# Kernel optimization log

Measured on AMD Instinct MI355X. Metric: run time of the kernel, lower is better.

## Reference

```python
"""Hybrid bidirectional encoder layer (parallel gated branches + product-key expert retrieval).

Inputs:
  x_prompt (BATCH, SEQ, D_MODEL), x_sample (DEC_BATCH, DEC_SEQ, D_MODEL), plus per-layer weights
  with a leading DEPTH axis (shared by both request groups).
Outputs:
  (y_prompt (BATCH, SEQ, D_MODEL), y_sample (DEC_BATCH, DEC_SEQ, D_MODEL)).

Per layer:
  h = RMSNorm(x); one combined projection h @ w_in -> [q | k | v | glu_a | glu_b | gates]
  branch A: Conformer conv module (GLU -> centred depthwise conv(31) -> LayerNorm -> swish -> pointwise to D_MODEL)
  branch B: dilated sliding-window attention, 3 head groups with (window, dilation) = (128,1),(512,4),(2048,16),
            partial rotary on the first quarter of each head dim; groups combined per head slot by softmax-denominator weights,
            then projected to D_MODEL
  merged = sigmoid(gate_B) * attn + sigmoid(gate_A) * conv; x = x + merged @ w_out
  x = x + PEER(RMSNorm(x))
Final RMSNorm.
"""
import jax, jax.numpy as jnp
from jax import lax
import numpy as np

D_MODEL = 1024
BATCH = 8
SEQ = 8192
DEPTH = 1
DEC_BATCH = 16
DEC_SEQ = 4096

HEAD_DIM = 64
N_GROUPS = 3
HEADS_PER_GROUP = 4
ATTN_WIDTH = N_GROUPS * HEADS_PER_GROUP * HEAD_DIM
ATTN_OUT_WIDTH = HEADS_PER_GROUP * HEAD_DIM
WINDOWS = (128, 512, 2048)
DILATIONS = (1, 4, 16)
ROT_DIM = HEAD_DIM // 4
ROPE_THETA = 500000.0
Q_BLOCK = 128
NEG_INF = -1e30
CONV_WIDTH = 512
CONV_KERNEL = 31
N_BRANCHES = 2
IN_COLS = 3 * ATTN_WIDTH + 2 * CONV_WIDTH + N_BRANCHES * D_MODEL
PEER_HEADS = 8
N_SUBKEYS = 128
N_EXPERTS = N_SUBKEYS * N_SUBKEYS
PEER_KEY_DIM = 256
PEER_TOPK = 16
TOKEN_BLOCK = 128
EPS = 1e-6


def rms_norm(x, g):
    xf = x.astype(jnp.float32)
    y = xf * lax.rsqrt(jnp.mean(xf * xf, axis=-1, keepdims=True) + EPS)
    return (y * g.astype(jnp.float32)).astype(x.dtype)


def partial_rotary(x, pos):
    half = ROT_DIM // 2
    inv = ROPE_THETA ** (-jnp.arange(half, dtype=jnp.float32) * 2.0 / ROT_DIM)
    ang = pos.astype(jnp.float32)[:, None] * inv[None, :]
    cos = jnp.cos(ang)[None, :, None, None, :]
    sin = jnp.sin(ang)[None, :, None, None, :]
    xf = x.astype(jnp.float32)
    x1 = xf[..., :half]
    x2 = xf[..., half:ROT_DIM]
    out = jnp.concatenate([x1 * cos - x2 * sin, x1 * sin + x2 * cos, xf[..., ROT_DIM:]], axis=-1)
    return out.astype(x.dtype)


def dilation_offsets():
    return np.stack([d * np.arange(-(w // (2 * d)), w // (2 * d) + 1)
                     for w, d in zip(WINDOWS, DILATIONS)]).astype(np.int32)


def dilated_attention(q, k, v):
    B, S = q.shape[0], q.shape[1]
    offs = jnp.asarray(dilation_offsets())
    scale = HEAD_DIM ** -0.5
    gather = jax.vmap(lambda t, ix: jnp.take(t, ix, axis=1), in_axes=(2, 0), out_axes=2)

    def block(i):
        start = i * Q_BLOCK
        pos = start + jnp.arange(Q_BLOCK, dtype=jnp.int32)
        idx = pos[None, :, None] + offs[:, None, :]
        valid = (idx >= 0) & (idx < S)
        idxc = jnp.clip(idx, 0, S - 1)
        qb = lax.dynamic_slice_in_dim(q, start, Q_BLOCK, axis=1)
        kb = gather(k, idxc)
        vb = gather(v, idxc)
        s = jnp.einsum('bqghd,bqgjhd->bqghj', qb, kb).astype(jnp.float32) * scale
        mask = jnp.transpose(valid, (1, 0, 2))[None, :, :, None, :]
        s = jnp.where(mask, s, NEG_INF)
        m = jnp.max(s, axis=-1, keepdims=True)
        p = jnp.exp(s - m)
        den = jnp.sum(p, axis=-1)
        o = jnp.einsum('bqghj,bqgjhd->bqghd', p.astype(vb.dtype), vb).astype(jnp.float32) / den[..., None]
        lse = m[..., 0] + jnp.log(den)
        w = jax.nn.softmax(lse, axis=2)
        out = jnp.sum(w[..., None] * o, axis=2)
        return out.astype(q.dtype)

    out = lax.map(block, jnp.arange(S // Q_BLOCK))
    return jnp.transpose(out, (1, 0, 2, 3, 4)).reshape(B, S, ATTN_OUT_WIDTH)


def conv_module(a, b, dw_w, dw_b, ln_g, ln_b, pw_w, pw_b):
    u = a * jax.nn.sigmoid(b)
    u = lax.conv_general_dilated(
        u, dw_w[:, None, :].astype(u.dtype), window_strides=(1,),
        padding=[(CONV_KERNEL // 2, CONV_KERNEL // 2)],
        dimension_numbers=('NWC', 'WIO', 'NWC'),
        feature_group_count=CONV_WIDTH) + dw_b
    uf = u.astype(jnp.float32)
    mu = jnp.mean(uf, axis=-1, keepdims=True)
    var = jnp.mean(jnp.square(uf - mu), axis=-1, keepdims=True)
    un = ((uf - mu) * lax.rsqrt(var + EPS) * ln_g.astype(jnp.float32) + ln_b.astype(jnp.float32)).astype(u.dtype)
    return jax.nn.silu(un) @ pw_w + pw_b


def peer(x, wq, keys, u, v):
    shape = x.shape
    t = x.reshape(-1, D_MODEL)
    n_blocks = t.shape[0] // TOKEN_BLOCK

    def block(xb):
        q = (xb @ wq).reshape(TOKEN_BLOCK, PEER_HEADS, 2, PEER_KEY_DIM // 2)
        s = jnp.einsum('thcd,hckd->thck', q, keys).astype(jnp.float32)
        s_top, i_top = lax.top_k(s, PEER_TOPK)
        cand = (s_top[:, :, 0, :, None] + s_top[:, :, 1, None, :]).reshape(TOKEN_BLOCK, PEER_HEADS, PEER_TOPK * PEER_TOPK)
        cand_id = (i_top[:, :, 0, :, None] * N_SUBKEYS + i_top[:, :, 1, None, :]).reshape(TOKEN_BLOCK, PEER_HEADS, PEER_TOPK * PEER_TOPK)
        best, sel = lax.top_k(cand, PEER_TOPK)
        ids = jnp.take_along_axis(cand_id, sel, axis=-1)
        g = jax.nn.softmax(best, axis=-1)
        u_sel = u[ids]
        v_sel = v[ids]
        act = jax.nn.gelu(jnp.einsum('td,thkd->thk', xb, u_sel).astype(jnp.float32), approximate=False)
        return jnp.einsum('thk,thkd->td', (g * act).astype(xb.dtype), v_sel)

    out = lax.map(block, t.reshape(n_blocks, TOKEN_BLOCK, D_MODEL))
    return out.reshape(shape)


def encoder_layer(x, norm1_g, w_in, b_gate, w_attn_up, conv_dw_w, conv_dw_b, conv_ln_g, conv_ln_b,
                  conv_pw_w, conv_pw_b, w_out, norm2_g, peer_wq, peer_keys, peer_u, peer_v):
    B, S, _ = x.shape
    h = rms_norm(x, norm1_g)
    proj = h @ w_in
    cuts = np.cumsum([ATTN_WIDTH, ATTN_WIDTH, ATTN_WIDTH, CONV_WIDTH, CONV_WIDTH]).tolist()
    q, k, vv, glu_a, glu_b, gates = jnp.split(proj, cuts, axis=-1)
    hs = (B, S, N_GROUPS, HEADS_PER_GROUP, HEAD_DIM)
    pos = jnp.arange(S, dtype=jnp.int32)
    q = partial_rotary(q.reshape(hs), pos)
    k = partial_rotary(k.reshape(hs), pos)
    attn = dilated_attention(q, k, vv.reshape(hs)) @ w_attn_up
    conv = conv_module(glu_a, glu_b, conv_dw_w, conv_dw_b, conv_ln_g, conv_ln_b, conv_pw_w, conv_pw_b)
    g = jax.nn.sigmoid((gates + b_gate).astype(jnp.float32)).astype(x.dtype).reshape(B, S, N_BRANCHES, D_MODEL)
    mixed = g[:, :, 0, :] * attn + g[:, :, 1, :] * conv
    x = x + mixed @ w_out
    x = x + peer(rms_norm(x, norm2_g), peer_wq, peer_keys, peer_u, peer_v)
    return x


def setup_inputs(seed: int = 0) -> dict:
    key = jax.random.key(seed)
    ks = jax.random.split(key, 20)
    f32 = jnp.float32
    nrm = lambda k, shape, s: jax.random.normal(k, shape, f32) * s
    L = DEPTH
    return {
        "x_prompt": nrm(ks[0], (BATCH, SEQ, D_MODEL), 1.0),
        "x_sample": nrm(ks[1], (DEC_BATCH, DEC_SEQ, D_MODEL), 1.0),
        "norm1_g": 1.0 + nrm(ks[2], (L, D_MODEL), 0.02),
        "w_in": nrm(ks[3], (L, D_MODEL, IN_COLS), D_MODEL ** -0.5),
        "b_gate": nrm(ks[4], (L, N_BRANCHES * D_MODEL), 0.02),
        "w_attn_up": nrm(ks[5], (L, ATTN_OUT_WIDTH, D_MODEL), ATTN_OUT_WIDTH ** -0.5),
        "conv_dw_w": nrm(ks[6], (L, CONV_KERNEL, CONV_WIDTH), CONV_KERNEL ** -0.5),
        "conv_dw_b": nrm(ks[7], (L, CONV_WIDTH), 0.02),
        "conv_ln_g": 1.0 + nrm(ks[8], (L, CONV_WIDTH), 0.02),
        "conv_ln_b": nrm(ks[9], (L, CONV_WIDTH), 0.02),
        "conv_pw_w": nrm(ks[10], (L, CONV_WIDTH, D_MODEL), CONV_WIDTH ** -0.5),
        "conv_pw_b": nrm(ks[11], (L, D_MODEL), 0.02),
        "w_out": nrm(ks[12], (L, D_MODEL, D_MODEL), D_MODEL ** -0.5),
        "norm2_g": 1.0 + nrm(ks[13], (L, D_MODEL), 0.02),
        "peer_wq": nrm(ks[14], (L, D_MODEL, PEER_HEADS * PEER_KEY_DIM), D_MODEL ** -0.5),
        "peer_keys": nrm(ks[15], (L, PEER_HEADS, 2, N_SUBKEYS, PEER_KEY_DIM // 2), (PEER_KEY_DIM // 2) ** -0.5),
        "peer_u": nrm(ks[16], (L, N_EXPERTS, D_MODEL), D_MODEL ** -0.5),
        "peer_v": nrm(ks[17], (L, N_EXPERTS, D_MODEL), (PEER_HEADS * PEER_TOPK) ** -0.5),
        "final_g": 1.0 + nrm(ks[18], (D_MODEL,), 0.02),
    }


def reference(x_prompt, x_sample, norm1_g, w_in, b_gate, w_attn_up, conv_dw_w, conv_dw_b, conv_ln_g,
              conv_ln_b, conv_pw_w, conv_pw_b, w_out, norm2_g, peer_wq, peer_keys, peer_u, peer_v, final_g):
    hp = x_prompt
    hsmp = x_sample
    for l in range(DEPTH):
        args = (norm1_g[l], w_in[l], b_gate[l], w_attn_up[l], conv_dw_w[l], conv_dw_b[l], conv_ln_g[l],
                conv_ln_b[l], conv_pw_w[l], conv_pw_b[l], w_out[l], norm2_g[l], peer_wq[l], peer_keys[l],
                peer_u[l], peer_v[l])
        hp = encoder_layer(hp, *args)
        hsmp = encoder_layer(hsmp, *args)
    y_prompt = rms_norm(hp, final_g)
    y_sample = rms_norm(hsmp, final_g)
    return (y_prompt, y_sample)
```

## Files before the change

### kernel.hip

```cpp
#include <hip/hip_runtime.h>
#include <hip/hip_cooperative_groups.h>
#include <cstdio>
#include <cmath>
#include <cstring>
namespace cg = cooperative_groups;

#define DI __device__ __forceinline__
typedef unsigned short bf16_t;
typedef short bf16x8 __attribute__((ext_vector_type(8)));
typedef short s16x4 __attribute__((ext_vector_type(4)));
typedef float f32x16 __attribute__((ext_vector_type(16)));
typedef __bf16 bf16v2 __attribute__((ext_vector_type(2)));
typedef float f32v2 __attribute__((ext_vector_type(2)));
typedef unsigned u32x4 __attribute__((ext_vector_type(4)));
typedef unsigned u32x2 __attribute__((ext_vector_type(2)));
#define MFMA(a, b, c) __builtin_amdgcn_mfma_f32_32x32x16_bf16((a), (b), (c), 0, 0, 0)

constexpr int T_TOK = 131072;
constexpr int DM = 1024;
constexpr int NPANEL = T_TOK / 128;
constexpr int IN_COLS = 5376;
constexpr int N_EXP = 16384;

constexpr size_t OFF_WIN = 0;
constexpr size_t OFF_WUP = OFF_WIN + (size_t)5376 * 1024 * 2;
constexpr size_t OFF_PW = OFF_WUP + (size_t)1024 * 256 * 2;
constexpr size_t OFF_WOUT = OFF_PW + (size_t)1024 * 512 * 2;
constexpr size_t OFF_WQ = OFF_WOUT + (size_t)1024 * 1024 * 2;
constexpr size_t OFF_KEYS = OFF_WQ + (size_t)2048 * 1024 * 2;
constexpr size_t OFF_UB = OFF_KEYS + (size_t)16 * 128 * 128 * 2;
constexpr size_t OFF_VB = OFF_UB + (size_t)N_EXP * 1024 * 2;
constexpr size_t OFF_ROT = OFF_VB + (size_t)N_EXP * 1024 * 2;
constexpr size_t OFF_H = OFF_ROT + (size_t)8192 * 16 * 4;
constexpr size_t OFF_V = OFF_H + (size_t)T_TOK * 1024 * 2;
constexpr size_t OFF_CA = OFF_V + (size_t)T_TOK * 1024 * 2;
constexpr size_t OFF_AOP = OFF_CA + (size_t)T_TOK * 512 * 2;
constexpr size_t OFF_LSE = OFF_AOP + (size_t)T_TOK * 768 * 2;
constexpr size_t OFF_QP = OFF_LSE + (size_t)T_TOK * 12 * 4;
constexpr size_t WS_NEED = OFF_QP + (size_t)512 * 65536;
constexpr size_t OOFF_Q = 0;
constexpr size_t OOFF_K = (size_t)T_TOK * 768 * 2;
constexpr size_t OOFF_U = (size_t)T_TOK * 768 * 4;

#ifndef PSTEPS
#define PSTEPS 31
#endif
constexpr int SMEM_BYTES = 73728 + 512;
constexpr int LDT = 72;
constexpr int LDC = 132;

struct Params {
  const float *x_prompt, *x_sample, *norm1_g, *w_in, *b_gate, *w_attn_up, *conv_dw_w, *conv_dw_b, *conv_ln_g,
      *conv_ln_b, *conv_pw_w, *conv_pw_b, *w_out, *norm2_g, *peer_wq, *peer_keys, *peer_u, *peer_v, *final_g;
  float* out;
  char* ws;
  float if0, if1, if2, if3, if4, if5, if6, if7;
  int phase_lo, phase_hi;
};

DI unsigned pack_bf16(float a, float b) {
  f32v2 v = {a, b};
  return __builtin_bit_cast(unsigned, __builtin_convertvector(v, bf16v2));
}
DI float bf_lo(unsigned u) { return __uint_as_float(u << 16); }
DI float bf_hi(unsigned u) { return __uint_as_float(u & 0xffff0000u); }
DI int crow(int i, int h) { return (i & 3) + 8 * (i >> 2) + 4 * h; }
DI float sigmoidf_(float x) { return 1.0f / (1.0f + __expf(-x)); }
DI const float* xrow_ptr(const Params& p, int t) {
  return t < 65536 ? p.x_prompt + (size_t)t * DM : p.x_sample + (size_t)(t - 65536) * DM;
}
DI float wave_sum(float v) {
#pragma unroll
  for (int o = 32; o >= 1; o >>= 1) v += __shfl_xor(v, o);
  return v;
}
DI unsigned ord_key(float s) {
  unsigned u = __float_as_uint(s);
  return (u & 0x80000000u) ? ~u : (u | 0x80000000u);
}
DI float ord_dec(unsigned k) {
  unsigned b = (k & 0x80000000u) ? (k & 0x7fffffffu) : ~k;
  return __uint_as_float(b);
}
DI int win_colmap(int np) {
  if (np < 2304 || np >= 3328) return np;
  int t = (np - 2304) >> 7, r = (np - 2304) & 127;
  return r < 64 ? 2304 + 64 * t + r : 2816 + 64 * t + (r - 64);
}

DI void gemm_tile(const bf16_t* __restrict__ A, int lda, const bf16_t* __restrict__ B, int ldb, int K,
                  f32x16 (&acc)[2][2], char* smem) {
  const int tid = threadIdx.x, lane = tid & 63, w = tid >> 6, wm = w >> 1, wn = w & 1;
  bf16_t* sA = (bf16_t*)smem;
  bf16_t* sB = sA + 2 * 128 * LDT;
  const int r0 = tid >> 3, c0 = tid & 7;
  const bf16_t* ga = A + (size_t)r0 * lda + c0 * 8;
  const bf16_t* gb = B + (size_t)r0 * ldb + c0 * 8;
  u32x4 ra[4], rb[4];
#pragma unroll
  for (int i = 0; i < 4; ++i) {
    ra[i] = *(const u32x4*)(ga + (size_t)(32 * i) * lda);
    rb[i] = *(const u32x4*)(gb + (size_t)(32 * i) * ldb);
  }
  __syncthreads();
#pragma unroll
  for (int i = 0; i < 4; ++i) {
    *(u32x4*)(sA + (r0 + 32 * i) * LDT + c0 * 8) = ra[i];
    *(u32x4*)(sB + (r0 + 32 * i) * LDT + c0 * 8) = rb[i];
  }
  __syncthreads();
  const int nk = K >> 6;
  for (int kt = 0; kt < nk; ++kt) {
    const int cur = kt & 1;
    if (kt + 1 < nk) {
#pragma unroll
      for (int i = 0; i < 4; ++i) {
        ra[i] = *(const u32x4*)(ga + (size_t)(32 * i) * lda + (kt + 1) * 64);
        rb[i] = *(const u32x4*)(gb + (size_t)(32 * i) * ldb + (kt + 1) * 64);
      }
    }
    const bf16_t* a_ = sA + cur * 128 * LDT + (wm * 64 + (lane & 31)) * LDT + (lane >> 5) * 8;
    const bf16_t* b_ = sB + cur * 128 * LDT + (wn * 64 + (lane & 31)) * LDT + (lane >> 5) * 8;
#pragma unroll
    for (int kk = 0; kk < 4; ++kk) {
      bf16x8 a0 = *(const bf16x8*)(a_ + kk * 16);
      bf16x8 a1 = *(const bf16x8*)(a_ + 32 * LDT + kk * 16);
      bf16x8 b0 = *(const bf16x8*)(b_ + kk * 16);
      bf16x8 b1 = *(const bf16x8*)(b_ + 32 * LDT + kk * 16);
      acc[0][0] = MFMA(a0, b0, acc[0][0]);
      acc[0][1] = MFMA(a0, b1, acc[0][1]);
      acc[1][0] = MFMA(a1, b0, acc[1][0]);
      acc[1][1] = MFMA(a1, b1, acc[1][1]);
    }
    if (kt + 1 < nk) {
      bf16_t* dA = sA + (cur ^ 1) * 128 * LDT;
      bf16_t* dB = sB + (cur ^ 1) * 128 * LDT;
#pragma unroll
      for (int i = 0; i < 4; ++i) {
        *(u32x4*)(dA + (r0 + 32 * i) * LDT + c0 * 8) = ra[i];
        *(u32x4*)(dB + (r0 + 32 * i) * LDT + c0 * 8) = rb[i];
      }
    }
    __syncthreads();
  }
}
DI void zero_acc(f32x16 (&acc)[2][2]) {
#pragma unroll
  for (int a = 0; a < 2; ++a)
#pragma unroll
    for (int b = 0; b < 2; ++b)
#pragma unroll
      for (int i = 0; i < 16; ++i) acc[a][b][i] = 0.f;
}
DI void acc_to_lds(const f32x16 (&acc)[2][2], float* sC) {
  const int tid = threadIdx.x, lane = tid & 63, w = tid >> 6, wm = w >> 1, wn = w & 1, h = lane >> 5;
#pragma unroll
  for (int mi = 0; mi < 2; ++mi)
#pragma unroll
    for (int ni = 0; ni < 2; ++ni)
#pragma unroll
      for (int i = 0; i < 16; ++i)
        sC[(wm * 64 + mi * 32 + crow(i, h)) * LDC + wn * 64 + ni * 32 + (lane & 31)] = acc[mi][ni][i];
  __syncthreads();
}
DI void ld8(const float* s, float (&v)[8]) {
  float4 a = *(const float4*)s, b = *(const float4*)(s + 4);
  v[0] = a.x; v[1] = a.y; v[2] = a.z; v[3] = a.w; v[4] = b.x; v[5] = b.y; v[6] = b.z; v[7] = b.w;
}
DI u32x4 pack8(const float (&v)[8]) {
  u32x4 o;
  o.x = pack_bf16(v[0], v[1]); o.y = pack_bf16(v[2], v[3]); o.z = pack_bf16(v[4], v[5]); o.w = pack_bf16(v[6], v[7]);
  return o;
}

DI void transpose_tile(const float* __restrict__ src, int N, bf16_t* __restrict__ dst, int K, int k0, int n0,
                       bool is_win, float* sT) {
  const int tid = threadIdx.x;
  __syncthreads();
#pragma unroll 4
  for (int i = 0; i < 16; ++i) {
    int k = i * 4 + (tid >> 6), nn = tid & 63;
    int np = n0 + nn;
    int col = is_win ? win_colmap(np) : np;
    sT[k * 65 + nn] = src[(size_t)(k0 + k) * N + col];
  }
  __syncthreads();
#pragma unroll 4
  for (int i = 0; i < 16; ++i) {
    int nn = i * 4 + (tid >> 6), k = tid & 63;
    float v = sT[k * 65 + nn];
    dst[(size_t)(n0 + nn) * K + k0 + k] = (bf16_t)(pack_bf16(v, 0.f) & 0xffff);
  }
}
DI void convert_flat(const float* __restrict__ src, bf16_t* __restrict__ dst, size_t n4) {
  for (size_t i = (size_t)blockIdx.x * 256 + threadIdx.x; i < n4; i += (size_t)gridDim.x * 256) {
    float4 v = ((const float4*)src)[i];
    u32x2 o; o.x = pack_bf16(v.x, v.y); o.y = pack_bf16(v.z, v.w);
    ((u32x2*)dst)[i] = o;
  }
}
constexpr float U_SCALE = 64.0f, V_SCALE = 32.0f;
DI unsigned pk4_fp8(float a, float b, float c, float d) {
  int r = 0;
  r = __builtin_amdgcn_cvt_pk_fp8_f32(a, b, r, false);
  r = __builtin_amdgcn_cvt_pk_fp8_f32(c, d, r, true);
  return (unsigned)r;
}
DI void convert_fp8(const float* __restrict__ src, u32x4* __restrict__ dst, size_t n16, float sc) {
  for (size_t i = (size_t)blockIdx.x * 256 + threadIdx.x; i < n16; i += (size_t)gridDim.x * 256) {
    const float4* s4 = (const float4*)src + i * 4;
    float4 a = s4[0], b = s4[1], c = s4[2], d = s4[3];
    u32x4 o;
    o.x = pk4_fp8(a.x * sc, a.y * sc, a.z * sc, a.w * sc);
    o.y = pk4_fp8(b.x * sc, b.y * sc, b.z * sc, b.w * sc);
    o.z = pk4_fp8(c.x * sc, c.y * sc, c.z * sc, c.w * sc);
    o.w = pk4_fp8(d.x * sc, d.y * sc, d.z * sc, d.w * sc);
    dst[i] = o;
  }
}
DI void phase_prep(const Params& p, char* smem) {
  const int tid = threadIdx.x;
  float* sT = (float*)smem;
  for (int tile = blockIdx.x; tile < 2304; tile += gridDim.x) {
    int tl = tile;
    if (tl < 1344) { transpose_tile(p.w_in, IN_COLS, (bf16_t*)(p.ws + OFF_WIN), 1024, (tl / 84) * 64, (tl % 84) * 64, true, sT); continue; }
    tl -= 1344;
    if (tl < 512) { transpose_tile(p.peer_wq, 2048, (bf16_t*)(p.ws + OFF_WQ), 1024, (tl / 32) * 64, (tl % 32) * 64, false, sT); continue; }
    tl -= 512;
    if (tl < 256) { transpose_tile(p.w_out, 1024, (bf16_t*)(p.ws + OFF_WOUT), 1024, (tl / 16) * 64, (tl % 16) * 64, false, sT); continue; }
    tl -= 256;
    if (tl < 128) { transpose_tile(p.conv_pw_w, 1024, (bf16_t*)(p.ws + OFF_PW), 512, (tl / 16) * 64, (tl % 16) * 64, false, sT); continue; }
    tl -= 128;
    transpose_tile(p.w_attn_up, 1024, (bf16_t*)(p.ws + OFF_WUP), 256, (tl / 16) * 64, (tl % 16) * 64, false, sT);
  }
  convert_flat(p.peer_keys, (bf16_t*)(p.ws + OFF_KEYS), (size_t)16 * 128 * 128 / 4);
  convert_fp8(p.peer_u, (u32x4*)(p.ws + OFF_UB), (size_t)N_EXP * 1024 / 16, U_SCALE);
  convert_fp8(p.peer_v, (u32x4*)(p.ws + OFF_VB), (size_t)N_EXP * 1024 / 16, V_SCALE);
  float* rot = (float*)(p.ws + OFF_ROT);
  for (int i = blockIdx.x * 256 + tid; i < 8192 * 8; i += gridDim.x * 256) {
    int pos = i >> 3, j = i & 7;
    float fr = j == 0 ? p.if0 : j == 1 ? p.if1 : j == 2 ? p.if2 : j == 3 ? p.if3 : j == 4 ? p.if4 : j == 5 ? p.if5 : j == 6 ? p.if6 : p.if7;
    float ang = (float)pos * fr;
    double a = (double)ang;
    double kq = rint(a * 0.15915494309189535);
    float r = (float)(a - kq * 6.283185307179586);
    rot[pos * 16 + j] = cosf(r);
    rot[pos * 16 + 8 + j] = sinf(r);
  }
  bf16_t* H = (bf16_t*)(p.ws + OFF_H);
  const int lane = tid & 63;
  for (int t = blockIdx.x * 4 + (tid >> 6); t < T_TOK; t += gridDim.x * 4) {
    const float* xr = xrow_ptr(p, t);
    float4 v[4];
    float ss = 0.f;
#pragma unroll
    for (int i = 0; i < 4; ++i) {
      v[i] = *(const float4*)(xr + i * 256 + lane * 4);
      ss += v[i].x * v[i].x + v[i].y * v[i].y + v[i].z * v[i].z + v[i].w * v[i].w;
    }
    ss = wave_sum(ss);
    float rstd = rsqrtf(ss * (1.0f / 1024.0f) + 1e-6f);
#pragma unroll
    for (int i = 0; i < 4; ++i) {
      float4 g = *(const float4*)(p.norm1_g + i * 256 + lane * 4);
      u32x2 o;
      o.x = pack_bf16(v[i].x * rstd * g.x, v[i].y * rstd * g.y);
      o.y = pack_bf16(v[i].z * rstd * g.z, v[i].w * rstd * g.w);
      *(u32x2*)(H + (size_t)t * 1024 + i * 256 + lane * 4) = o;
    }
  }
}

DI void phase_inproj(const Params& p, char* smem) {
  const int tid = threadIdx.x;
  const bf16_t* H = (const bf16_t*)(p.ws + OFF_H);
  const bf16_t* Win = (const bf16_t*)(p.ws + OFF_WIN);
  const float* rot = (const float*)(p.ws + OFF_ROT);
  bf16_t* Q = (bf16_t*)((char*)p.out + OOFF_Q);
  bf16_t* Kb = (bf16_t*)((char*)p.out + OOFF_K);
  bf16_t* U = (bf16_t*)((char*)p.out + OOFF_U);
  bf16_t* V = (bf16_t*)(p.ws + OFF_V);
  float* sC = (float*)smem;
  for (int panel = blockIdx.x; panel < NPANEL; panel += gridDim.x) {
    const bf16_t* Ap = H + (size_t)panel * 128 * 1024;
    for (int nt = 0; nt < 26; ++nt) {
      f32x16 acc[2][2];
      zero_acc(acc);
      gemm_tile(Ap, 1024, Win + (size_t)nt * 128 * 1024, 1024, 1024, acc, smem);
      acc_to_lds(acc, sC);
      const int c8 = tid & 15;
#pragma unroll 1
      for (int i = 0; i < 8; ++i) {
        const int row = i * 16 + (tid >> 4);
        const int t = panel * 128 + row;
        float v[8];
        ld8(sC + row * LDC + c8 * 8, v);
        if (nt < 12) {
          const int hc = c8 & 7;
          float pv[8];
#pragma unroll
          for (int j = 0; j < 8; ++j) pv[j] = __shfl_xor(v[j], 1);
          if (hc < 2) {
            const int pos = t < 65536 ? (t & 8191) : (t & 4095);
            const float* cs = rot + pos * 16;
#pragma unroll
            for (int j = 0; j < 8; ++j) {
              float c = cs[j], s = cs[8 + j];
              v[j] = (hc == 0) ? (v[j] * c - pv[j] * s) : (pv[j] * s + v[j] * c);
            }
          }
          if (nt < 6) {
#pragma unroll
            for (int j = 0; j < 8; ++j) v[j] *= 0.125f;
            *(u32x4*)(Q + (size_t)t * 768 + nt * 128 + c8 * 8) = pack8(v);
          } else {
            *(u32x4*)(Kb + (size_t)t * 768 + (nt - 6) * 128 + c8 * 8) = pack8(v);
          }
        } else if (nt < 18) {
          *(u32x4*)(V + (size_t)t * 768 + (nt - 12) * 128 + c8 * 8) = pack8(v);
        } else {
          if (c8 < 8) {
            float b[8];
            ld8(sC + row * LDC + 64 + c8 * 8, b);
#pragma unroll
            for (int j = 0; j < 8; ++j) v[j] = v[j] * sigmoidf_(b[j]);
            *(u32x4*)(U + (size_t)t * 512 + (nt - 18) * 64 + c8 * 8) = pack8(v);
          }
        }
      }
    }
  }
}

DI void attn_item(const Params& p, int idx, char* smem) {
  const int tid = threadIdx.x, lane = tid & 63, w = tid >> 6, h = lane >> 5, l31 = lane & 31;
  const int tb = idx / 12, head = idx % 12, g = head >> 2;
  const int log2d = g * 2;
  const int t0 = tb * 128;
  const int S = t0 < 65536 ? 8192 : 4096;
  const int seq0 = t0 & ~(S - 1);
  const int li = (t0 - seq0) >> 7;
  const int r = li & ((1 << log2d) - 1), b = li >> log2d;
  const int Sc = S >> log2d;
  const bf16_t* Q = (const bf16_t*)((const char*)p.out + OOFF_Q);
  const bf16_t* Kb = (const bf16_t*)((const char*)p.out + OOFF_K);
  const bf16_t* V = (const bf16_t*)(p.ws + OFF_V);
  bf16_t* AOP = (bf16_t*)(p.ws + OFF_AOP);
  float* LSE = (float*)(p.ws + OFF_LSE);
  bf16_t* sK = (bf16_t*)smem;
  bf16_t* sV = sK + 256 * 72;
  unsigned* sV32 = (unsigned*)sV;
  const int kc0 = b * 128 - 64;
  __syncthreads();
#pragma unroll
  for (int i = 0; i < 8; ++i) {
    int chunk = tid + 256 * i;
    int key = chunk >> 3, c = chunk & 7;
    int kc = kc0 + key;
    u32x4 val = u32x4{0u, 0u, 0u, 0u};
    if (kc >= 0 && kc < Sc) val = *(const u32x4*)(Kb + (size_t)(seq0 + r + (kc << log2d)) * 768 + head * 64 + c * 8);
    *(u32x4*)(sK + key * 72 + c * 8) = val;
  }
#pragma unroll
  for (int it = 0; it < 4; ++it) {
    int pairLow = tid & 15, dc = (tid >> 4) & 7, pairHigh = (tid >> 7) + 2 * it;
    int pair = pairHigh * 16 + pairLow;
    int kcA = kc0 + 2 * pair, kcB = kcA + 1;
    u32x4 va = u32x4{0u, 0u, 0u, 0u}, vb = u32x4{0u, 0u, 0u, 0u};
    if (kcA >= 0 && kcA < Sc) va = *(const u32x4*)(V + (size_t)(seq0 + r + (kcA << log2d)) * 768 + head * 64 + dc * 8);
    if (kcB >= 0 && kcB < Sc) vb = *(const u32x4*)(V + (size_t)(seq0 + r + (kcB << log2d)) * 768 + head * 64 + dc * 8);
    unsigned wa[4] = {va.x, va.y, va.z, va.w}, wb[4] = {vb.x, vb.y, vb.z, vb.w};
#pragma unroll
    for (int j = 0; j < 4; ++j) {
      sV32[(dc * 8 + 2 * j) * 132 + pair] = (wa[j] & 0xffffu) | (wb[j] << 16);
      sV32[(dc * 8 + 2 * j + 1) * 132 + pair] = (wa[j] >> 16) | (wb[j] & 0xffff0000u);
    }
  }
  const int qi = b * 128 + 32 * w + l31;
  const int tq = seq0 + r + (qi << log2d);
  bf16x8 qf[4];
#pragma unroll
  for (int kk = 0; kk < 4; ++kk) qf[kk] = *(const bf16x8*)(Q + (size_t)tq * 768 + head * 64 + kk * 16 + h * 8);
  __syncthreads();
  f32x16 s[5];
#pragma unroll
  for (int kb = 0; kb < 5; ++kb) {
#pragma unroll
    for (int i = 0; i < 16; ++i) s[kb][i] = 0.f;
#pragma unroll
    for (int kk = 0; kk < 4; ++kk) {
      bf16x8 a = *(const bf16x8*)(sK + (32 * w + kb * 32 + l31) * 72 + kk * 16 + h * 8);
      s[kb] = MFMA(a, qf[kk], s[kb]);
    }
  }
  const int kcbase = kc0 + 32 * w;
  float mx = -1e30f;
#pragma unroll
  for (int kb = 0; kb < 5; ++kb)
#pragma unroll
    for (int i = 0; i < 16; ++i) {
      int kc = kcbase + kb * 32 + crow(i, h);
      int dd = kc - qi;
      bool valid = (kc >= 0) && (kc < Sc) && (dd >= -64) && (dd <= 64);
      float sv = valid ? s[kb][i] : -1e30f;
      s[kb][i] = sv;
      mx = fmaxf(mx, sv);
    }
  mx = fmaxf(mx, __shfl_xor(mx, 32));
  float den = 0.f;
#pragma unroll
  for (int kb = 0; kb < 5; ++kb)
#pragma unroll
    for (int i = 0; i < 16; ++i) {
      float pv = __expf(s[kb][i] - mx);
      s[kb][i] = pv;
      den += pv;
    }
  den += __shfl_xor(den, 32);
  f32x16 o[2];
#pragma unroll
  for (int i = 0; i < 16; ++i) { o[0][i] = 0.f; o[1][i] = 0.f; }
#pragma unroll
  for (int kb = 0; kb < 5; ++kb)
#pragma unroll
    for (int sidx = 0; sidx < 2; ++sidx) {
      u32x4 pk;
      pk.x = pack_bf16(s[kb][8 * sidx + 0], s[kb][8 * sidx + 1]);
      pk.y = pack_bf16(s[kb][8 * sidx + 2], s[kb][8 * sidx + 3]);
      pk.z = pack_bf16(s[kb][8 * sidx + 4], s[kb][8 * sidx + 5]);
      pk.w = pack_bf16(s[kb][8 * sidx + 6], s[kb][8 * sidx + 7]);
      bf16x8 pf = __builtin_bit_cast(bf16x8, pk);
#pragma unroll
      for (int db = 0; db < 2; ++db) {
        const bf16_t* vp = sV + (db * 32 + l31) * 264 + 32 * w + kb * 32 + 16 * sidx + 4 * h;
        s16x4 lo = *(const s16x4*)vp;
        s16x4 hi = *(const s16x4*)(vp + 8);
        bf16x8 a = __builtin_shufflevector(lo, hi, 0, 1, 2, 3, 4, 5, 6, 7);
        o[db] = MFMA(a, pf, o[db]);
      }
    }
  const float inv = 1.0f / den;
  const int hh = head & 3;
  bf16_t* dst = AOP + (size_t)tq * 768 + g * 256 + hh * 64;
#pragma unroll
  for (int db = 0; db < 2; ++db)
#pragma unroll
    for (int i4 = 0; i4 < 4; ++i4) {
      u32x2 ov;
      ov.x = pack_bf16(o[db][4 * i4 + 0] * inv, o[db][4 * i4 + 1] * inv);
      ov.y = pack_bf16(o[db][4 * i4 + 2] * inv, o[db][4 * i4 + 3] * inv);
      *(u32x2*)(dst + db * 32 + 8 * i4 + 4 * h) = ov;
    }
  if (h == 0) LSE[(size_t)tq * 12 + head] = mx + __logf(den);
}

DI void conv_item(const Params& p, int ci, char* smem) {
  const int tid = threadIdx.x;
  const int t0 = ci * 32;
  const int S = t0 < 65536 ? 8192 : 4096;
  const int seq0 = t0 & ~(S - 1);
  const bf16_t* U = (const bf16_t*)((const char*)p.out + OOFF_U);
  bf16_t* CA = (bf16_t*)(p.ws + OFF_CA);
  unsigned* sU32 = (unsigned*)smem;
  __syncthreads();
  for (int q = tid; q < 62 * 64; q += 256) {
    int row = q >> 6, c = q & 63;
    int tr = t0 - 15 + row;
    u32x4 val = u32x4{0u, 0u, 0u, 0u};
    if (tr >= seq0 && tr < seq0 + S) val = *(const u32x4*)(U + (size_t)tr * 512 + c * 8);
    *(u32x4*)(sU32 + row * 256 + c * 4) = val;
  }
  const float2 bv = *(const float2*)(p.conv_dw_b + 2 * tid);
  float* red = (float*)smem;
  float* stat = (float*)(smem + 63488);
  __syncthreads();
  float c0[32], c1[32];
#pragma unroll
  for (int t = 0; t < 32; ++t) { c0[t] = bv.x; c1[t] = bv.y; }
#pragma unroll 1
  for (int j = 0; j < 31; ++j) {
    const float2 wv = *(const float2*)(p.conv_dw_w + j * 512 + 2 * tid);
#pragma unroll
    for (int t = 0; t < 32; ++t) {
      unsigned u = sU32[(t + j) * 256 + tid];
      c0[t] += bf_lo(u) * wv.x;
      c1[t] += bf_hi(u) * wv.y;
    }
  }
  __syncthreads();
  const int tok = tid >> 3, part = tid & 7;
#pragma unroll
  for (int t = 0; t < 32; ++t) red[t * 256 + tid] = c0[t] + c1[t];
  __syncthreads();
  {
    float sacc = 0.f;
#pragma unroll 8
    for (int k = 0; k < 32; ++k) sacc += red[tok * 256 + ((k * 8 + part + tok * 8) & 255)];
    sacc += __shfl_xor(sacc, 1); sacc += __shfl_xor(sacc, 2); sacc += __shfl_xor(sacc, 4);
    if (part == 0) stat[tok] = sacc * (1.0f / 512.0f);
  }
  __syncthreads();
#pragma unroll
  for (int t = 0; t < 32; ++t) {
    float m = stat[t];
    c0[t] -= m; c1[t] -= m;
    red[t * 256 + tid] = c0[t] * c0[t] + c1[t] * c1[t];
  }
  __syncthreads();
  {
    float sacc = 0.f;
#pragma unroll 8
    for (int k = 0; k < 32; ++k) sacc += red[tok * 256 + ((k * 8 + part + tok * 8) & 255)];
    sacc += __shfl_xor(sacc, 1); sacc += __shfl_xor(sacc, 2); sacc += __shfl_xor(sacc, 4);
    if (part == 0) stat[32 + tok] = rsqrtf(sacc * (1.0f / 512.0f) + 1e-6f);
  }
  __syncthreads();
  const float2 lg = *(const float2*)(p.conv_ln_g + 2 * tid);
  const float2 lb = *(const float2*)(p.conv_ln_b + 2 * tid);
#pragma unroll
  for (int t = 0; t < 32; ++t) {
    float rs = stat[32 + t];
    float y0 = c0[t] * rs * lg.x + lb.x;
    float y1 = c1[t] * rs * lg.y + lb.y;
    y0 = y0 * sigmoidf_(y0);
    y1 = y1 * sigmoidf_(y1);
    *(unsigned*)(CA + (size_t)(t0 + t) * 512 + 2 * tid) = pack_bf16(y0, y1);
  }
}

DI void phase_mixers(const Params& p, char* smem) {
  const int n_attn = NPANEL * 12, n_conv = T_TOK / 32;
  for (int it = blockIdx.x; it < n_attn + n_conv; it += gridDim.x) {
#ifndef NO_ATTN
    if (it < n_attn) attn_item(p, it, smem);
#endif
#ifndef NO_CONV
    if (it >= n_attn) conv_item(p, it - n_attn, smem);
#endif
  }
}

DI void store_tile_bf16(const float* sC, bf16_t* dst, int ldd) {
  const int tid = threadIdx.x, c8 = tid & 15;
#pragma unroll 2
  for (int i = 0; i < 8; ++i) {
    int row = i * 16 + (tid >> 4);
    float v[8];
    ld8(sC + row * LDC + c8 * 8, v);
    *(u32x4*)(dst + (size_t)row * ldd + c8 * 8) = pack8(v);
  }
}


DI unsigned umax_(unsigned a, unsigned b) { return a > b ? a : b; }
DI unsigned umin_(unsigned a, unsigned b) { return a < b ? a : b; }
DI unsigned dpp_max16(unsigned x) {
  unsigned t;
  t = (unsigned)__builtin_amdgcn_update_dpp(0, (int)x, 0xB1, 0xF, 0xF, false); x = umax_(x, t);
  t = (unsigned)__builtin_amdgcn_update_dpp(0, (int)x, 0x4E, 0xF, 0xF, false); x = umax_(x, t);
  t = (unsigned)__builtin_amdgcn_update_dpp(0, (int)x, 0x141, 0xF, 0xF, false); x = umax_(x, t);
  t = (unsigned)__builtin_amdgcn_update_dpp(0, (int)x, 0x140, 0xF, 0xF, false); x = umax_(x, t);
  return x;
}
#define CE_(a, b) { unsigned hi_ = umax_(a, b), lo_ = umin_(a, b); a = hi_; b = lo_; }
DI unsigned top16_from8(unsigned (&v)[8], int li) {
  CE_(v[0], v[1]); CE_(v[2], v[3]); CE_(v[4], v[5]); CE_(v[6], v[7]);
  CE_(v[0], v[2]); CE_(v[1], v[3]); CE_(v[4], v[6]); CE_(v[5], v[7]);
  CE_(v[1], v[2]); CE_(v[5], v[6]);
  CE_(v[0], v[4]); CE_(v[1], v[5]); CE_(v[2], v[6]); CE_(v[3], v[7]);
  CE_(v[2], v[4]); CE_(v[3], v[5]);
  CE_(v[1], v[2]); CE_(v[3], v[4]); CE_(v[5], v[6]);
  unsigned res = 0;
#pragma unroll
  for (int it = 0; it < 16; ++it) {
    const unsigned m = dpp_max16(v[0]);
    if (li == it) res = m;
    const bool own = (v[0] == m);
#pragma unroll
    for (int q = 0; q < 7; ++q) v[q] = own ? v[q + 1] : v[q];
    v[7] = own ? 0u : v[7];
  }
  return res;
}
DI unsigned top16_from4(unsigned (&v)[4], int li) {
  CE_(v[0], v[1]); CE_(v[2], v[3]); CE_(v[0], v[2]); CE_(v[1], v[3]); CE_(v[1], v[2]);
  unsigned res = 0;
#pragma unroll
  for (int it = 0; it < 16; ++it) {
    const unsigned m = dpp_max16(v[0]);
    if (li == it) res = m;
    const bool own = (v[0] == m);
    v[0] = own ? v[1] : v[0]; v[1] = own ? v[2] : v[1]; v[2] = own ? v[3] : v[2]; v[3] = own ? 0u : v[3];
  }
  return res;
}
DI unsigned slot_ab(int s) {
  int a, b;
  if (s < 16) { a = 0; b = s; }
  else if (s < 24) { a = 1; b = s - 16; }
  else if (s < 29) { a = 2; b = s - 24; }
  else if (s < 33) { a = 3; b = s - 29; }
  else if (s < 36) { a = 4; b = s - 33; }
  else if (s < 38) { a = 5; b = s - 36; }
  else if (s < 40) { a = 6; b = s - 38; }
  else if (s < 42) { a = 7; b = s - 40; }
  else if (s < 50) { a = s - 34; b = 0; }
  else { a = 0; b = 0; }
  return (unsigned)(a | (b << 4));
}

DI void phase_panel(const Params& p, char* smem) {
  const int tid = threadIdx.x, lane = tid & 63, w = tid >> 6, wn = w & 1, h = lane >> 5, l31 = lane & 31;
  bf16_t* H = (bf16_t*)(p.ws + OFF_H);
  const bf16_t* Win = (const bf16_t*)(p.ws + OFF_WIN);
  const bf16_t* Wup = (const bf16_t*)(p.ws + OFF_WUP);
  const bf16_t* Pw = (const bf16_t*)(p.ws + OFF_PW);
  const bf16_t* Wout = (const bf16_t*)(p.ws + OFF_WOUT);
  const bf16_t* Wq = (const bf16_t*)(p.ws + OFF_WQ);
  const bf16_t* Keys = (const bf16_t*)(p.ws + OFF_KEYS);
  const bf16_t* CA = (const bf16_t*)(p.ws + OFF_CA);
  bf16_t* AOP = (bf16_t*)(p.ws + OFF_AOP);
  const float* LSE = (const float*)(p.ws + OFF_LSE);
  bf16_t* MIX = (bf16_t*)(p.ws + OFF_V);
  bf16_t* QP = (bf16_t*)(p.ws + OFF_QP + (size_t)blockIdx.x * 65536);
  unsigned* topb = (unsigned*)(p.ws + OFF_QP + (size_t)blockIdx.x * 65536 + 32768);
  float* sC = (float*)smem;
  unsigned* sCu = (unsigned*)smem;
  float* srs = (float*)(smem + 73728);
  const int li16 = lane & 15, rg = lane >> 4, gbase = lane & 48;
  const unsigned pabp = slot_ab(li16 * 4) | (slot_ab(li16 * 4 + 1) << 8) | (slot_ab(li16 * 4 + 2) << 16) | (slot_ab(li16 * 4 + 3) << 24);
  for (int panel = blockIdx.x; panel < NPANEL; panel += gridDim.x) {
    const int tbase = panel * 128;
    const bf16_t* Hp = H + (size_t)tbase * 1024;
#if PSTEPS & 1
    __syncthreads();
    for (int q = tid; q < 128 * 32; q += 256) {
      int row = q >> 5, c = q & 31;
      int t = tbase + row, hh = c >> 3;
      float l0 = LSE[(size_t)t * 12 + hh], l1 = LSE[(size_t)t * 12 + 4 + hh], l2 = LSE[(size_t)t * 12 + 8 + hh];
      float m = fmaxf(l0, fmaxf(l1, l2));
      float e0 = __expf(l0 - m), e1 = __expf(l1 - m), e2 = __expf(l2 - m);
      float is = 1.0f / (e0 + e1 + e2);
      e0 *= is; e1 *= is; e2 *= is;
      bf16_t* base = AOP + (size_t)t * 768 + c * 8;
      u32x4 p0 = *(const u32x4*)base, p1 = *(const u32x4*)(base + 256), p2 = *(const u32x4*)(base + 512);
      unsigned a0[4] = {p0.x, p0.y, p0.z, p0.w}, a1[4] = {p1.x, p1.y, p1.z, p1.w}, a2[4] = {p2.x, p2.y, p2.z, p2.w};
      u32x4 o;
      unsigned ov[4];
#pragma unroll
      for (int j = 0; j < 4; ++j) {
        float lo = e0 * bf_lo(a0[j]) + e1 * bf_lo(a1[j]) + e2 * bf_lo(a2[j]);
        float hi = e0 * bf_hi(a0[j]) + e1 * bf_hi(a1[j]) + e2 * bf_hi(a2[j]);
        ov[j] = pack_bf16(lo, hi);
      }
      o.x = ov[0]; o.y = ov[1]; o.z = ov[2]; o.w = ov[3];
      *(u32x4*)base = o;
    }
    __syncthreads();
#endif
#if PSTEPS & 2
    for (int pass = 0; pass < 2; ++pass) {
      for (int nt = 0; nt < 8; ++nt) {
        const int c8 = tid & 15;
        {
          f32x16 acc[2][2];
          zero_acc(acc);
          gemm_tile(Hp, 1024, Win + (size_t)(3328 + pass * 1024 + nt * 128) * 1024, 1024, 1024, acc, smem);
          acc_to_lds(acc, sC);
          const float* bgp = p.b_gate + pass * 1024 + nt * 128 + c8 * 8;
          float4 b0 = *(const float4*)bgp, b1 = *(const float4*)(bgp + 4);
#pragma unroll 2
          for (int i = 0; i < 8; ++i) {
            int row = i * 16 + (tid >> 4);
            float v[8];
            ld8(sC + row * LDC + c8 * 8, v);
            v[0] = sigmoidf_(v[0] + b0.x); v[1] = sigmoidf_(v[1] + b0.y); v[2] = sigmoidf_(v[2] + b0.z); v[3] = sigmoidf_(v[3] + b0.w);
            v[4] = sigmoidf_(v[4] + b1.x); v[5] = sigmoidf_(v[5] + b1.y); v[6] = sigmoidf_(v[6] + b1.z); v[7] = sigmoidf_(v[7] + b1.w);
            *(u32x4*)(QP + row * 128 + c8 * 8) = pack8(v);
          }
        }
        {
          f32x16 acc[2][2];
          zero_acc(acc);
          {
            const bf16_t* A2 = pass ? CA + (size_t)tbase * 512 : AOP + (size_t)tbase * 768;
            const int lda2 = pass ? 512 : 768, K2 = pass ? 512 : 256;
            const bf16_t* B2 = pass ? Pw + (size_t)(nt * 128) * 512 : Wup + (size_t)(nt * 128) * 256;
            gemm_tile(A2, lda2, B2, K2, K2, acc, smem);
          }
          acc_to_lds(acc, sC);
          bf16_t* dstt = MIX + (size_t)tbase * 1024 + nt * 128;
          float4 b0 = make_float4(0.f, 0.f, 0.f, 0.f), b1 = b0;
          if (pass) { const float* pbp = p.conv_pw_b + nt * 128 + c8 * 8; b0 = *(const float4*)pbp; b1 = *(const float4*)(pbp + 4); }
#pragma unroll 2
          for (int i = 0; i < 8; ++i) {
            int row = i * 16 + (tid >> 4);
            float v[8];
            ld8(sC + row * LDC + c8 * 8, v);
            u32x4 g = *(const u32x4*)(QP + row * 128 + c8 * 8);
            v[0] = (v[0] + b0.x) * bf_lo(g.x); v[1] = (v[1] + b0.y) * bf_hi(g.x);
            v[2] = (v[2] + b0.z) * bf_lo(g.y); v[3] = (v[3] + b0.w) * bf_hi(g.y);
            v[4] = (v[4] + b1.x) * bf_lo(g.z); v[5] = (v[5] + b1.y) * bf_hi(g.z);
            v[6] = (v[6] + b1.z) * bf_lo(g.w); v[7] = (v[7] + b1.w) * bf_hi(g.w);
            u32x4* dp = (u32x4*)(dstt + (size_t)row * 1024 + c8 * 8);
            if (pass) {
              u32x4 o = *dp;
              v[0] += bf_lo(o.x); v[1] += bf_hi(o.x); v[2] += bf_lo(o.y); v[3] += bf_hi(o.y);
              v[4] += bf_lo(o.z); v[5] += bf_hi(o.z); v[6] += bf_lo(o.w); v[7] += bf_hi(o.w);
            }
            *dp = pack8(v);
          }
        }
      }
    }
#endif
#if PSTEPS & 4
    if (tid < 128) srs[tid] = 0.f;
    for (int nt = 0; nt < 8; ++nt) {
      f32x16 acc[2][2];
#ifndef GEMM_REP
#define GEMM_REP 1
#endif
#pragma unroll 1
      for (int rep = 0; rep < GEMM_REP; ++rep) {
        zero_acc(acc);
        gemm_tile(MIX + (size_t)tbase * 1024, 1024, Wout + (size_t)(nt * 128) * 1024, 1024, 1024, acc, smem);
      }
      acc_to_lds(acc, sC);
      const int c8 = tid & 15;
#pragma unroll 2
      for (int i = 0; i < 8; ++i) {
        int row = i * 16 + (tid >> 4);
        int t = tbase + row;
        float v[8];
        ld8(sC + row * LDC + c8 * 8, v);
        const float* xr = xrow_ptr(p, t) + nt * 128 + c8 * 8;
        float4 xa = *(const float4*)xr, xb = *(const float4*)(xr + 4);
        v[0] += xa.x; v[1] += xa.y; v[2] += xa.z; v[3] += xa.w;
        v[4] += xb.x; v[5] += xb.y; v[6] += xb.z; v[7] += xb.w;
        float* od = p.out + (size_t)t * 1024 + nt * 128 + c8 * 8;
        *(float4*)od = make_float4(v[0], v[1], v[2], v[3]);
        *(float4*)(od + 4) = make_float4(v[4], v[5], v[6], v[7]);
        float sq = 0.f;
#pragma unroll
        for (int j = 0; j < 8; ++j) sq += v[j] * v[j];
        sq += __shfl_xor(sq, 1); sq += __shfl_xor(sq, 2); sq += __shfl_xor(sq, 4); sq += __shfl_xor(sq, 8);
        if (c8 == 0) srs[row] += sq;
      }
    }
    __syncthreads();
    if (tid < 128) srs[tid] = rsqrtf(srs[tid] * (1.0f / 1024.0f) + 1e-6f);
    __syncthreads();
#endif
#if PSTEPS & 8
    for (int q = tid; q < 128 * 128; q += 256) {
      int row = q >> 7, c = q & 127;
      int t = tbase + row;
      float rs = srs[row];
      const float* xs = p.out + (size_t)t * 1024 + c * 8;
      float4 xa = *(const float4*)xs, xb = *(const float4*)(xs + 4);
      float4 ga = *(const float4*)(p.norm2_g + c * 8), gb = *(const float4*)(p.norm2_g + c * 8 + 4);
      float v[8] = {xa.x * rs * ga.x, xa.y * rs * ga.y, xa.z * rs * ga.z, xa.w * rs * ga.w,
                    xb.x * rs * gb.x, xb.y * rs * gb.y, xb.z * rs * gb.z, xb.w * rs * gb.w};
      *(u32x4*)(H + (size_t)t * 1024 + c * 8) = pack8(v);
    }
    __syncthreads();
#endif
  }
  __syncthreads();
  for (int panel = blockIdx.x; panel < NPANEL; panel += gridDim.x) {
    const int tbase = panel * 128;
    const bf16_t* Hp = H + (size_t)tbase * 1024;
#if PSTEPS & 16
    for (int hd = 0; hd < 8; ++hd) {
      for (int c = 0; c < 2; ++c) {
        f32x16 acc[2][2];
        zero_acc(acc);
        gemm_tile(Hp, 1024, Wq + (size_t)((hd * 2 + c) * 128) * 1024, 1024, 1024, acc, smem);
        acc_to_lds(acc, sC);
        store_tile_bf16(sC, QP, 128);
        __syncthreads();
        zero_acc(acc);
        gemm_tile(QP, 128, Keys + (size_t)(hd * 2 + c) * 128 * 128, 128, 128, acc, smem);
        acc_to_lds(acc, sC);
#ifndef TOPK_REP
#define TOPK_REP 1
#endif
#pragma unroll 1
        for (int G_ = 0; G_ < 8 * TOPK_REP; ++G_) {
          const int row = w * 32 + (G_ & 7) * 4 + rg;
          unsigned k0mine = 0;
          if (c == 1) k0mine = topb[row * 16 + li16];
          unsigned v8[8];
          {
            float f[8];
            ld8(sC + row * LDC + li16 * 8, f);
#pragma unroll
            for (int q = 0; q < 8; ++q) v8[q] = (ord_key(f[q]) & ~127u) | (unsigned)(li16 * 8 + q);
          }
          const unsigned res = top16_from8(v8, li16);
          if (c == 0) {
            topb[row * 16 + li16] = res;
          } else {
            unsigned ck[4];
#pragma unroll
            for (int q = 0; q < 4; ++q) {
              const int a = (pabp >> (8 * q)) & 15, b = (pabp >> (8 * q + 4)) & 15;
              const unsigned ka = __shfl(k0mine, gbase | a), kb_ = __shfl(res, gbase | b);
              const float sum = ord_dec(ka & ~127u) + ord_dec(kb_ & ~127u);
              const int slot = li16 * 4 + q;
              ck[q] = slot < 50 ? ((ord_key(sum) & ~63u) | (unsigned)slot) : 0u;
            }
            const unsigned best = top16_from4(ck, li16);
            const int slot_b = (int)(best & 63u);
            const unsigned pk = __shfl(pabp, gbase | (slot_b >> 2));
            const unsigned ab = (pk >> (8 * (slot_b & 3))) & 255u;
            const unsigned i0 = __shfl(k0mine, gbase | (int)(ab & 15u)) & 127u;
            const unsigned i1 = __shfl(res, gbase | (int)(ab >> 4)) & 127u;
            const int id = (int)(i0 * 128u + i1);
            const float val = ord_dec(best & ~63u);
            const float top = __shfl(val, gbase);
            const float e = __expf(val - top);
            float es = e;
            es += __shfl_xor(es, 1); es += __shfl_xor(es, 2); es += __shfl_xor(es, 4); es += __shfl_xor(es, 8);
            char* rowp = (char*)(AOP + (size_t)(tbase + row) * 768);
            ((int*)(rowp + 512))[hd * 16 + li16] = id;
            ((float*)(rowp + 1024))[hd * 16 + li16] = e / es;
          }
        }
      }
    }
#endif
  }
}

DI float gelu_exact(float x) { return 0.5f * x * (1.0f + erff(x * 0.70710678118654752f)); }
DI float dot2bf(unsigned a, unsigned b, float c) {
  return __builtin_amdgcn_fdot2_f32_bf16(__builtin_bit_cast(bf16v2, a), __builtin_bit_cast(bf16v2, b), c, false);
}
#define FMA2(a, b, c) __builtin_elementwise_fma((a), (b), (c))
#define SB_() __builtin_amdgcn_sched_barrier(0)
#define CVT8(w, hi) __builtin_amdgcn_cvt_pk_f32_fp8((int)(w), (hi))
DI void peer_load_u(const unsigned char* UB, const int* idl, int ch, int sub, int li, u32x4 (&buf)[4][4]) {
#pragma unroll
  for (int g = 0; g < 4; ++g) {
    const int e = idl[(ch * 4 + g) * 4 + sub];
    const u32x4* urow = (const u32x4*)(UB + (size_t)e * 1024);
#pragma unroll
    for (int i = 0; i < 4; ++i) buf[g][i] = urow[i * 16 + li];
  }
}
DI void peer_comp_u(const u32x4 (&buf)[4][4], const f32v2 (&xf)[4][8], const float* gwl, float* cbuf, int ch, int sub, int li) {
  float mine = 0.f;
#pragma unroll
  for (int g = 0; g < 4; ++g) {
    f32v2 acc2 = {0.f, 0.f};
#pragma unroll
    for (int i = 0; i < 4; ++i) {
      acc2 = FMA2(CVT8(buf[g][i].x, false), xf[i][0], acc2);
      acc2 = FMA2(CVT8(buf[g][i].x, true), xf[i][1], acc2);
      acc2 = FMA2(CVT8(buf[g][i].y, false), xf[i][2], acc2);
      acc2 = FMA2(CVT8(buf[g][i].y, true), xf[i][3], acc2);
      acc2 = FMA2(CVT8(buf[g][i].z, false), xf[i][4], acc2);
      acc2 = FMA2(CVT8(buf[g][i].z, true), xf[i][5], acc2);
      acc2 = FMA2(CVT8(buf[g][i].w, false), xf[i][6], acc2);
      acc2 = FMA2(CVT8(buf[g][i].w, true), xf[i][7], acc2);
    }
    float acc = acc2.x + acc2.y;
    acc += __shfl_xor(acc, 1); acc += __shfl_xor(acc, 2); acc += __shfl_xor(acc, 4); acc += __shfl_xor(acc, 8);
    mine = (li == g) ? acc : mine;
  }
  if (li < 4) {
    const int j = (ch * 4 + li) * 4 + sub;
    cbuf[j] = gelu_exact(mine) * gwl[j] * (1.0f / V_SCALE);
  }
}
DI void peer_load_v(const unsigned char* VB, const int* idl, int ch, int lane, u32x4 (&buf)[16]) {
#pragma unroll
  for (int r = 0; r < 16; ++r) {
    const int e = idl[ch * 16 + r];
    buf[r] = ((const u32x4*)(VB + (size_t)e * 1024))[lane];
  }
}
DI void peer_comp_v(const u32x4 (&buf)[16], const float* cbuf, int ch, f32v2 (&o2)[8]) {
#pragma unroll
  for (int r = 0; r < 16; ++r) {
    const float c = cbuf[ch * 16 + r];
    const f32v2 c2 = {c, c};
    o2[0] = FMA2(c2, CVT8(buf[r].x, false), o2[0]);
    o2[1] = FMA2(c2, CVT8(buf[r].x, true), o2[1]);
    o2[2] = FMA2(c2, CVT8(buf[r].y, false), o2[2]);
    o2[3] = FMA2(c2, CVT8(buf[r].y, true), o2[3]);
    o2[4] = FMA2(c2, CVT8(buf[r].z, false), o2[4]);
    o2[5] = FMA2(c2, CVT8(buf[r].z, true), o2[5]);
    o2[6] = FMA2(c2, CVT8(buf[r].w, false), o2[6]);
    o2[7] = FMA2(c2, CVT8(buf[r].w, true), o2[7]);
  }
}
DI void wave_lds_sync() {
  __builtin_amdgcn_fence(__ATOMIC_RELEASE, "wavefront");
  __builtin_amdgcn_wave_barrier();
  __builtin_amdgcn_fence(__ATOMIC_ACQUIRE, "wavefront");
}
DI void phase_peer(const Params& p, char* smem, bool dummy) {
  const int tid = threadIdx.x, lane = tid & 63, w = tid >> 6, sub = lane >> 4, li = lane & 15;
  const bf16_t* XN = (const bf16_t*)(p.ws + OFF_H);
  const unsigned char* UB = (const unsigned char*)(p.ws + OFF_UB);
  const unsigned char* VB = (const unsigned char*)(p.ws + OFF_VB);
  const char* AOPc = p.ws + OFF_AOP;
  int* idl = (int*)smem + w * 384;
  float* gwl = (float*)(idl + 128);
  float* cbuf = (float*)(idl + 256);
  for (int t0 = blockIdx.x * 4 + w; t0 < T_TOK; t0 += gridDim.x * 4) {
    const int t = __builtin_amdgcn_readfirstlane(t0);
    const int* ids = (const int*)(AOPc + (size_t)t * 1536 + 512);
    const float* gw = (const float*)(AOPc + (size_t)t * 1536 + 1024);
    wave_lds_sync();
    {
      const int i0 = ids[lane], i1 = ids[64 + lane];
      const float g0 = gw[lane], g1 = gw[64 + lane];
      idl[lane] = i0; idl[64 + lane] = i1; gwl[lane] = g0; gwl[64 + lane] = g1;
    }
    f32v2 xf[4][8];
    {
      const u32x4* xrow = (const u32x4*)(XN + (size_t)t * 1024);
#pragma unroll
      for (int i = 0; i < 4; ++i) {
        u32x4 a = xrow[i * 32 + li * 2], b = xrow[i * 32 + li * 2 + 1];
        const float sc = 1.0f / U_SCALE;
        xf[i][0] = f32v2{bf_lo(a.x) * sc, bf_hi(a.x) * sc}; xf[i][1] = f32v2{bf_lo(a.y) * sc, bf_hi(a.y) * sc};
        xf[i][2] = f32v2{bf_lo(a.z) * sc, bf_hi(a.z) * sc}; xf[i][3] = f32v2{bf_lo(a.w) * sc, bf_hi(a.w) * sc};
        xf[i][4] = f32v2{bf_lo(b.x) * sc, bf_hi(b.x) * sc}; xf[i][5] = f32v2{bf_lo(b.y) * sc, bf_hi(b.y) * sc};
        xf[i][6] = f32v2{bf_lo(b.z) * sc, bf_hi(b.z) * sc}; xf[i][7] = f32v2{bf_lo(b.w) * sc, bf_hi(b.w) * sc};
      }
    }
    wave_lds_sync();
    {
      u32x4 bA[4][4], bB[4][4];
      peer_load_u(UB, idl, 0, sub, li, bA);
      SB_();
#pragma unroll 1
      for (int ch = 0; ch < 8; ch += 2) {
        peer_load_u(UB, idl, ch + 1, sub, li, bB);
        SB_();
        peer_comp_u(bA, xf, gwl, cbuf, ch, sub, li);
        SB_();
        if (ch + 2 < 8) peer_load_u(UB, idl, ch + 2, sub, li, bA);
        SB_();
        peer_comp_u(bB, xf, gwl, cbuf, ch + 1, sub, li);
        SB_();
      }
    }
    wave_lds_sync();
    f32v2 o2[8];
#pragma unroll
    for (int i = 0; i < 8; ++i) o2[i] = f32v2{0.f, 0.f};
    {
      u32x4 vA[16], vB[16];
      peer_load_v(VB, idl, 0, lane, vA);
      SB_();
#pragma unroll 1
      for (int ch = 0; ch < 8; ch += 2) {
        peer_load_v(VB, idl, ch + 1, lane, vB);
        SB_();
        peer_comp_v(vA, cbuf, ch, o2);
        SB_();
        if (ch + 2 < 8) peer_load_v(VB, idl, ch + 2, lane, vA);
        SB_();
        peer_comp_v(vB, cbuf, ch + 1, o2);
        SB_();
      }
    }
    const float* xo = p.out + (size_t)t * 1024 + lane * 16;
    float* yo = (dummy ? (float*)(p.ws + OFF_V) + (size_t)(t & 65535) * 1024 : p.out + (size_t)t * 1024) + lane * 16;
    float o[16];
    float ss = 0.f;
#pragma unroll
    for (int q = 0; q < 4; ++q) {
      float4 a = *(const float4*)(xo + q * 4);
      o[q * 4 + 0] = o2[q * 2].x + a.x; o[q * 4 + 1] = o2[q * 2].y + a.y;
      o[q * 4 + 2] = o2[q * 2 + 1].x + a.z; o[q * 4 + 3] = o2[q * 2 + 1].y + a.w;
    }
#pragma unroll
    for (int i = 0; i < 16; ++i) ss += o[i] * o[i];
    ss = wave_sum(ss);
    const float rstd = rsqrtf(ss * (1.0f / 1024.0f) + 1e-6f);
#pragma unroll
    for (int q = 0; q < 4; ++q) {
      float4 g = *(const float4*)(p.final_g + lane * 16 + q * 4);
      *(float4*)(yo + q * 4) = make_float4(o[q * 4 + 0] * rstd * g.x, o[q * 4 + 1] * rstd * g.y, o[q * 4 + 2] * rstd * g.z, o[q * 4 + 3] * rstd * g.w);
    }
  }
}

__global__ void __launch_bounds__(256, 2) mega_kernel(Params p) {
  __shared__ __attribute__((aligned(16))) char smem[SMEM_BYTES];
  cg::grid_group grid = cg::this_grid();
#ifndef PHASE_MASK
#define PHASE_MASK 31
#endif
  const int lo = p.phase_lo, hi = p.phase_hi;
#ifndef PROBE_DUP
#define PROBE_DUP 0
#endif
  if (PROBE_DUP & 1) {
    phase_prep(p, smem); grid.sync();
    phase_inproj(p, smem); grid.sync();
    phase_mixers(p, smem); grid.sync();
  }
  if (lo <= 0 && 0 < hi) { if (PHASE_MASK & 1) phase_prep(p, smem); if (1 < hi) grid.sync(); }
  if (lo <= 1 && 1 < hi) { if (PHASE_MASK & 2) phase_inproj(p, smem); if (2 < hi) grid.sync(); }
  if (lo <= 2 && 2 < hi) { if (PHASE_MASK & 4) phase_mixers(p, smem); if (3 < hi) grid.sync(); }
  if (lo <= 3 && 3 < hi) { if (PHASE_MASK & 8) phase_panel(p, smem); if (4 < hi) grid.sync(); }
  if (PROBE_DUP & 2) { phase_peer(p, smem, true); grid.sync(); }
  if (lo <= 4 && 4 < hi) { if (PHASE_MASK & 16) phase_peer(p, smem, false); }
}

extern "C" void kernel_launch(void* const* d_in, const int* in_sizes, int n_in, void* d_out, int out_size,
                              void* d_ws, size_t ws_size, hipStream_t stream) {
  (void)in_sizes; (void)n_in; (void)out_size;
  if (ws_size < WS_NEED) {
    fprintf(stderr, "workspace too small: %zu < %zu\n", ws_size, (size_t)WS_NEED);
    return;
  }
  static int grid_blocks = 0;
  if (!grid_blocks) {
    int dev = 0, cus = 0, per_cu = 0;
    hipGetDevice(&dev);
    hipDeviceGetAttribute(&cus, hipDeviceAttributeMultiprocessorCount, dev);
    hipOccupancyMaxActiveBlocksPerMultiprocessor(&per_cu, mega_kernel, 256, 0);
    if (per_cu < 1) per_cu = 1;
    if (per_cu > 2) per_cu = 2;
    grid_blocks = cus * per_cu;
    if (grid_blocks > 512) grid_blocks = 512;
  }
  Params p;
  memset(&p, 0, sizeof(p));
  const float** pp = (const float**)&p;
  for (int i = 0; i < 19; ++i) pp[i] = (const float*)d_in[i];
  p.out = (float*)d_out;
  p.ws = (char*)d_ws;
  { float* f = &p.if0; for (int i = 0; i < 8; ++i) f[i] = (float)pow(500000.0, -(double)i * 2.0 / 16.0); }
  p.phase_lo = 0;
  p.phase_hi = 5;
  void* args[] = {&p};
  hipError_t e = hipLaunchCooperativeKernel((void*)mega_kernel, dim3(grid_blocks), dim3(256), args, 0, stream);
  if (e != hipSuccess) fprintf(stderr, "cooperative launch failed: %s (grid %d)\n", hipGetErrorString(e), grid_blocks);
}
```

Baseline: 10.48 ms.

## Split panel phase into grid-wide sub-phases with XCD-aware tile scheduling

Breaks the monolithic per-panel phase into separate grid-synchronised phases (attention combine, gated mix GEMMs, output projection, RMSNorm, PEER query/top-k). Work is distributed as (panel, column-tile) items grouped per XCD so each die reuses the same activation panels in its cache. The GEMM main loop is unrolled by two with a second register prefetch stage, rotary tables are staged in LDS, and the PEER pass is split into a coefficient pass that writes to a new workspace buffer and a value-gather pass. This adds extra grid syncs, workspace traffic and a larger LDS footprint, which may lower occupancy.

```diff
diff --git a/kernel.hip b/kernel.hip
--- a/kernel.hip
+++ b/kernel.hip
@@ -14,6 +14,7 @@
 typedef float f32v2 __attribute__((ext_vector_type(2)));
 typedef unsigned u32x4 __attribute__((ext_vector_type(4)));
 typedef unsigned u32x2 __attribute__((ext_vector_type(2)));
+#define SB_() __builtin_amdgcn_sched_barrier(0)
 #define MFMA(a, b, c) __builtin_amdgcn_mfma_f32_32x32x16_bf16((a), (b), (c), 0, 0, 0)
 
 constexpr int T_TOK = 131072;
@@ -37,7 +38,8 @@
 constexpr size_t OFF_AOP = OFF_CA + (size_t)T_TOK * 512 * 2;
 constexpr size_t OFF_LSE = OFF_AOP + (size_t)T_TOK * 768 * 2;
 constexpr size_t OFF_QP = OFF_LSE + (size_t)T_TOK * 12 * 4;
-constexpr size_t WS_NEED = OFF_QP + (size_t)512 * 65536;
+constexpr size_t OFF_CB = OFF_QP + (size_t)512 * 65536;
+constexpr size_t WS_NEED = OFF_CB + (size_t)T_TOK * 128 * 4;
 constexpr size_t OOFF_Q = 0;
 constexpr size_t OOFF_K = (size_t)T_TOK * 768 * 2;
 constexpr size_t OOFF_U = (size_t)T_TOK * 768 * 4;
@@ -45,7 +47,7 @@
 #ifndef PSTEPS
 #define PSTEPS 31
 #endif
-constexpr int SMEM_BYTES = 73728 + 512;
+constexpr int SMEM_BYTES = 128 * 132 * 4 + 8192;
 constexpr int LDT = 72;
 constexpr int LDC = 132;
 
@@ -88,6 +90,33 @@
   return r < 64 ? 2304 + 64 * t + r : 2816 + 64 * t + (r - 64);
 }
 
+DI void gemm_ldg(const bf16_t* ga, const bf16_t* gb, int lda, int ldb, int koff, u32x4 (&ra)[4], u32x4 (&rb)[4]) {
+#pragma unroll
+  for (int i = 0; i < 4; ++i) {
+    ra[i] = *(const u32x4*)(ga + (size_t)(32 * i) * lda + koff);
+    rb[i] = *(const u32x4*)(gb + (size_t)(32 * i) * ldb + koff);
+  }
+}
+DI void gemm_sts(bf16_t* dA, bf16_t* dB, int r0, int c0, const u32x4 (&ra)[4], const u32x4 (&rb)[4]) {
+#pragma unroll
+  for (int i = 0; i < 4; ++i) {
+    *(u32x4*)(dA + (r0 + 32 * i) * LDT + c0 * 8) = ra[i];
+    *(u32x4*)(dB + (r0 + 32 * i) * LDT + c0 * 8) = rb[i];
+  }
+}
+DI void gemm_mma(const bf16_t* a_, const bf16_t* b_, f32x16 (&acc)[2][2]) {
+#pragma unroll
+  for (int kk = 0; kk < 4; ++kk) {
+    bf16x8 a0 = *(const bf16x8*)(a_ + kk * 16);
+    bf16x8 a1 = *(const bf16x8*)(a_ + 32 * LDT + kk * 16);
+    bf16x8 b0 = *(const bf16x8*)(b_ + kk * 16);
+    bf16x8 b1 = *(const bf16x8*)(b_ + 32 * LDT + kk * 16);
+    acc[0][0] = MFMA(a0, b0, acc[0][0]);
+    acc[0][1] = MFMA(a0, b1, acc[0][1]);
+    acc[1][0] = MFMA(a1, b0, acc[1][0]);
+    acc[1][1] = MFMA(a1, b1, acc[1][1]);
+  }
+}
 DI void gemm_tile(const bf16_t* __restrict__ A, int lda, const bf16_t* __restrict__ B, int ldb, int K,
                   f32x16 (&acc)[2][2], char* smem) {
   const int tid = threadIdx.x, lane = tid & 63, w = tid >> 6, wm = w >> 1, wn = w & 1;
@@ -96,51 +125,49 @@
   const int r0 = tid >> 3, c0 = tid & 7;
   const bf16_t* ga = A + (size_t)r0 * lda + c0 * 8;
   const bf16_t* gb = B + (size_t)r0 * ldb + c0 * 8;
+  const int aoff = (wm * 64 + (lane & 31)) * LDT + (lane >> 5) * 8;
+  const int boff = (wn * 64 + (lane & 31)) * LDT + (lane >> 5) * 8;
+  u32x4 ra0[4], rb0[4], ra1[4], rb1[4];
+  gemm_ldg(ga, gb, lda, ldb, 0, ra0, rb0);
+  gemm_ldg(ga, gb, lda, ldb, 64, ra1, rb1);
+  __syncthreads();
+  gemm_sts(sA, sB, r0, c0, ra0, rb0);
+  __syncthreads();
+  const int nk = K >> 6;
+#pragma unroll 1
+  for (int kt = 0; kt < nk; kt += 2) {
+    if (kt + 2 < nk) gemm_ldg(ga, gb, lda, ldb, (kt + 2) * 64, ra0, rb0);
+    gemm_mma(sA + aoff, sB + boff, acc);
+    gemm_sts(sA + 128 * LDT, sB + 128 * LDT, r0, c0, ra1, rb1);
+    __syncthreads();
+    if (kt + 3 < nk) gemm_ldg(ga, gb, lda, ldb, (kt + 3) * 64, ra1, rb1);
+    gemm_mma(sA + 128 * LDT + aoff, sB + 128 * LDT + boff, acc);
+    if (kt + 2 < nk) gemm_sts(sA, sB, r0, c0, ra0, rb0);
+    __syncthreads();
+  }
+}
+DI void gemm_tile_s(const bf16_t* __restrict__ A, int lda, const bf16_t* __restrict__ B, int ldb, int K,
+                    f32x16 (&acc)[2][2], char* smem) {
+  const int tid = threadIdx.x, lane = tid & 63, w = tid >> 6, wm = w >> 1, wn = w & 1;
+  bf16_t* sA = (bf16_t*)smem;
+  bf16_t* sB = sA + 2 * 128 * LDT;
+  const int r0 = tid >> 3, c0 = tid & 7;
+  const bf16_t* ga = A + (size_t)r0 * lda + c0 * 8;
+  const bf16_t* gb = B + (size_t)r0 * ldb + c0 * 8;
+  const int aoff = (wm * 64 + (lane & 31)) * LDT + (lane >> 5) * 8;
+  const int boff = (wn * 64 + (lane & 31)) * LDT + (lane >> 5) * 8;
   u32x4 ra[4], rb[4];
-#pragma unroll
-  for (int i = 0; i < 4; ++i) {
-    ra[i] = *(const u32x4*)(ga + (size_t)(32 * i) * lda);
-    rb[i] = *(const u32x4*)(gb + (size_t)(32 * i) * ldb);
-  }
-  __syncthreads();
-#pragma unroll
-  for (int i = 0; i < 4; ++i) {
-    *(u32x4*)(sA + (r0 + 32 * i) * LDT + c0 * 8) = ra[i];
-    *(u32x4*)(sB + (r0 + 32 * i) * LDT + c0 * 8) = rb[i];
-  }
+  gemm_ldg(ga, gb, lda, ldb, 0, ra, rb);
+  __syncthreads();
+  gemm_sts(sA, sB, r0, c0, ra, rb);
   __syncthreads();
   const int nk = K >> 6;
+#pragma unroll 1
   for (int kt = 0; kt < nk; ++kt) {
     const int cur = kt & 1;
-    if (kt + 1 < nk) {
-#pragma unroll
-      for (int i = 0; i < 4; ++i) {
-        ra[i] = *(const u32x4*)(ga + (size_t)(32 * i) * lda + (kt + 1) * 64);
-        rb[i] = *(const u32x4*)(gb + (size_t)(32 * i) * ldb + (kt + 1) * 64);
-      }
-    }
-    const bf16_t* a_ = sA + cur * 128 * LDT + (wm * 64 + (lane & 31)) * LDT + (lane >> 5) * 8;
-    const bf16_t* b_ = sB + cur * 128 * LDT + (wn * 64 + (lane & 31)) * LDT + (lane >> 5) * 8;
-#pragma unroll
-    for (int kk = 0; kk < 4; ++kk) {
-      bf16x8 a0 = *(const bf16x8*)(a_ + kk * 16);
-      bf16x8 a1 = *(const bf16x8*)(a_ + 32 * LDT + kk * 16);
-      bf16x8 b0 = *(const bf16x8*)(b_ + kk * 16);
-      bf16x8 b1 = *(const bf16x8*)(b_ + 32 * LDT + kk * 16);
-      acc[0][0] = MFMA(a0, b0, acc[0][0]);
-      acc[0][1] = MFMA(a0, b1, acc[0][1]);
-      acc[1][0] = MFMA(a1, b0, acc[1][0]);
-      acc[1][1] = MFMA(a1, b1, acc[1][1]);
-    }
-    if (kt + 1 < nk) {
-      bf16_t* dA = sA + (cur ^ 1) * 128 * LDT;
-      bf16_t* dB = sB + (cur ^ 1) * 128 * LDT;
-#pragma unroll
-      for (int i = 0; i < 4; ++i) {
-        *(u32x4*)(dA + (r0 + 32 * i) * LDT + c0 * 8) = ra[i];
-        *(u32x4*)(dB + (r0 + 32 * i) * LDT + c0 * 8) = rb[i];
-      }
-    }
+    if (kt + 1 < nk) gemm_ldg(ga, gb, lda, ldb, (kt + 1) * 64, ra, rb);
+    gemm_mma(sA + cur * 128 * LDT + aoff, sB + cur * 128 * LDT + boff, acc);
+    if (kt + 1 < nk) gemm_sts(sA + (cur ^ 1) * 128 * LDT, sB + (cur ^ 1) * 128 * LDT, r0, c0, ra, rb);
     __syncthreads();
   }
 }
@@ -281,15 +308,26 @@
   bf16_t* U = (bf16_t*)((char*)p.out + OOFF_U);
   bf16_t* V = (bf16_t*)(p.ws + OFF_V);
   float* sC = (float*)smem;
-  for (int panel = blockIdx.x; panel < NPANEL; panel += gridDim.x) {
+  const int xcd = blockIdx.x & 7, slot = blockIdx.x >> 3, nslots = gridDim.x >> 3;
+  for (int g = slot; g < 128 * 26; g += nslots) {
+    const int pc = g / (8 * 26), rr_ = g - pc * 8 * 26;
+    const int nt = rr_ >> 3, panel = xcd * 128 + pc * 8 + (rr_ & 7);
     const bf16_t* Ap = H + (size_t)panel * 128 * 1024;
-    for (int nt = 0; nt < 26; ++nt) {
+    {
       f32x16 acc[2][2];
       zero_acc(acc);
       gemm_tile(Ap, 1024, Win + (size_t)nt * 128 * 1024, 1024, 1024, acc, smem);
+      float* srot = (float*)(smem + 128 * LDC * 4);
+      if (nt < 12) {
+        const int t0p = panel * 128;
+        const int pos0 = t0p < 65536 ? (t0p & 8191) : (t0p & 4095);
+        const float4* rs4 = (const float4*)(rot + pos0 * 16) + tid * 2;
+        float4 r0 = rs4[0], r1 = rs4[1];
+        ((float4*)srot)[tid * 2] = r0; ((float4*)srot)[tid * 2 + 1] = r1;
+      }
       acc_to_lds(acc, sC);
       const int c8 = tid & 15;
-#pragma unroll 1
+#pragma unroll 2
       for (int i = 0; i < 8; ++i) {
         const int row = i * 16 + (tid >> 4);
         const int t = panel * 128 + row;
@@ -301,8 +339,7 @@
 #pragma unroll
           for (int j = 0; j < 8; ++j) pv[j] = __shfl_xor(v[j], 1);
           if (hc < 2) {
-            const int pos = t < 65536 ? (t & 8191) : (t & 4095);
-            const float* cs = rot + pos * 16;
+            const float* cs = srot + row * 16;
 #pragma unroll
             for (int j = 0; j < 8; ++j) {
               float c = cs[j], s = cs[8 + j];
@@ -609,180 +646,208 @@
   return (unsigned)(a | (b << 4));
 }
 
-DI void phase_panel(const Params& p, char* smem) {
-  const int tid = threadIdx.x, lane = tid & 63, w = tid >> 6, wn = w & 1, h = lane >> 5, l31 = lane & 31;
-  bf16_t* H = (bf16_t*)(p.ws + OFF_H);
-  const bf16_t* Win = (const bf16_t*)(p.ws + OFF_WIN);
-  const bf16_t* Wup = (const bf16_t*)(p.ws + OFF_WUP);
-  const bf16_t* Pw = (const bf16_t*)(p.ws + OFF_PW);
-  const bf16_t* Wout = (const bf16_t*)(p.ws + OFF_WOUT);
-  const bf16_t* Wq = (const bf16_t*)(p.ws + OFF_WQ);
-  const bf16_t* Keys = (const bf16_t*)(p.ws + OFF_KEYS);
-  const bf16_t* CA = (const bf16_t*)(p.ws + OFF_CA);
+#define PANEL_PTRS \
+  bf16_t* H = (bf16_t*)(p.ws + OFF_H); \
+  const bf16_t* Win = (const bf16_t*)(p.ws + OFF_WIN); \
+  const bf16_t* Wup = (const bf16_t*)(p.ws + OFF_WUP); \
+  const bf16_t* Pw = (const bf16_t*)(p.ws + OFF_PW); \
+  const bf16_t* Wout = (const bf16_t*)(p.ws + OFF_WOUT); \
+  const bf16_t* Wq = (const bf16_t*)(p.ws + OFF_WQ); \
+  const bf16_t* Keys = (const bf16_t*)(p.ws + OFF_KEYS); \
+  const bf16_t* CA = (const bf16_t*)(p.ws + OFF_CA); \
+  bf16_t* AOP = (bf16_t*)(p.ws + OFF_AOP); \
+  const float* LSE = (const float*)(p.ws + OFF_LSE); \
+  bf16_t* MIX = (bf16_t*)(p.ws + OFF_V); \
+  bf16_t* QP = (bf16_t*)(p.ws + OFF_QP + (size_t)blockIdx.x * 65536); \
+  unsigned* topb = (unsigned*)(p.ws + OFF_QP + (size_t)blockIdx.x * 65536 + 32768); \
+  float* sC = (float*)smem; \
+  (void)H; (void)Win; (void)Wup; (void)Pw; (void)Wout; (void)Wq; (void)Keys; (void)CA; (void)AOP; (void)LSE; (void)MIX; (void)QP; (void)topb; (void)sC;
+
+DI void phase_combine(const Params& p) {
   bf16_t* AOP = (bf16_t*)(p.ws + OFF_AOP);
   const float* LSE = (const float*)(p.ws + OFF_LSE);
-  bf16_t* MIX = (bf16_t*)(p.ws + OFF_V);
-  bf16_t* QP = (bf16_t*)(p.ws + OFF_QP + (size_t)blockIdx.x * 65536);
-  unsigned* topb = (unsigned*)(p.ws + OFF_QP + (size_t)blockIdx.x * 65536 + 32768);
-  float* sC = (float*)smem;
-  unsigned* sCu = (unsigned*)smem;
-  float* srs = (float*)(smem + 73728);
+  for (int q = blockIdx.x * 256 + threadIdx.x; q < T_TOK * 32; q += gridDim.x * 256) {
+    int t = q >> 5, c = q & 31, hh = c >> 3;
+    float l0 = LSE[(size_t)t * 12 + hh], l1 = LSE[(size_t)t * 12 + 4 + hh], l2 = LSE[(size_t)t * 12 + 8 + hh];
+    float m = fmaxf(l0, fmaxf(l1, l2));
+    float e0 = __expf(l0 - m), e1 = __expf(l1 - m), e2 = __expf(l2 - m);
+    float is = 1.0f / (e0 + e1 + e2);
+    e0 *= is; e1 *= is; e2 *= is;
+    bf16_t* base = AOP + (size_t)t * 768 + c * 8;
+    u32x4 p0 = *(const u32x4*)base, p1 = *(const u32x4*)(base + 256), p2 = *(const u32x4*)(base + 512);
+    unsigned a0[4] = {p0.x, p0.y, p0.z, p0.w}, a1[4] = {p1.x, p1.y, p1.z, p1.w}, a2[4] = {p2.x, p2.y, p2.z, p2.w};
+    u32x4 o;
+    unsigned ov[4];
+#pragma unroll
+    for (int j = 0; j < 4; ++j) {
+      float lo = e0 * bf_lo(a0[j]) + e1 * bf_lo(a1[j]) + e2 * bf_lo(a2[j]);
+      float hi = e0 * bf_hi(a0[j]) + e1 * bf_hi(a1[j]) + e2 * bf_hi(a2[j]);
+      ov[j] = pack_bf16(lo, hi);
+    }
+    o.x = ov[0]; o.y = ov[1]; o.z = ov[2]; o.w = ov[3];
+    *(u32x4*)base = o;
+  }
+}
+
+DI void phase_mixed(const Params& p, char* smem) {
+  const int tid = threadIdx.x;
+  PANEL_PTRS
+  const int xcd = blockIdx.x & 7, slot = blockIdx.x >> 3, nslots = gridDim.x >> 3;
+  for (int g = slot; g < 128 * 8; g += nslots) {
+    const int pc = g >> 6, rr_ = g & 63;
+    const int nt = rr_ >> 3, panel = xcd * 128 + pc * 8 + (rr_ & 7);
+    const int tbase = panel * 128;
+    const bf16_t* Hp = H + (size_t)tbase * 1024;
+#pragma unroll 1
+    for (int pass = 0; pass < 2; ++pass) {
+      const int c8 = tid & 15;
+      {
+        f32x16 acc[2][2];
+        zero_acc(acc);
+        gemm_tile(Hp, 1024, Win + (size_t)(3328 + pass * 1024 + nt * 128) * 1024, 1024, 1024, acc, smem);
+        acc_to_lds(acc, sC);
+        const float* bgp = p.b_gate + pass * 1024 + nt * 128 + c8 * 8;
+        float4 b0 = *(const float4*)bgp, b1 = *(const float4*)(bgp + 4);
+#pragma unroll 4
+        for (int i = 0; i < 8; ++i) {
+          int row = i * 16 + (tid >> 4);
+          float v[8];
+          ld8(sC + row * LDC + c8 * 8, v);
+          v[0] = sigmoidf_(v[0] + b0.x); v[1] = sigmoidf_(v[1] + b0.y); v[2] = sigmoidf_(v[2] + b0.z); v[3] = sigmoidf_(v[3] + b0.w);
+          v[4] = sigmoidf_(v[4] + b1.x); v[5] = sigmoidf_(v[5] + b1.y); v[6] = sigmoidf_(v[6] + b1.z); v[7] = sigmoidf_(v[7] + b1.w);
+          *(u32x4*)(QP + row * 128 + c8 * 8) = pack8(v);
+        }
+      }
+      {
+        f32x16 acc[2][2];
+        zero_acc(acc);
+        {
+          const bf16_t* A2 = pass ? CA + (size_t)tbase * 512 : AOP + (size_t)tbase * 768;
+          const int lda2 = pass ? 512 : 768, K2 = pass ? 512 : 256;
+          const bf16_t* B2 = pass ? Pw + (size_t)(nt * 128) * 512 : Wup + (size_t)(nt * 128) * 256;
+          gemm_tile_s(A2, lda2, B2, K2, K2, acc, smem);
+        }
+        bf16_t* dstt = MIX + (size_t)tbase * 1024 + nt * 128;
+        u32x4 gqa[8], oa[8];
+#pragma unroll
+        for (int i = 0; i < 8; ++i) {
+          int row = i * 16 + (tid >> 4);
+          gqa[i] = *(const u32x4*)(QP + row * 128 + c8 * 8);
+          oa[i] = u32x4{0u, 0u, 0u, 0u};
+          if (pass) oa[i] = *(const u32x4*)(dstt + (size_t)row * 1024 + c8 * 8);
+        }
+        SB_();
+        acc_to_lds(acc, sC);
+        float4 b0 = make_float4(0.f, 0.f, 0.f, 0.f), b1 = b0;
+        if (pass) { const float* pbp = p.conv_pw_b + nt * 128 + c8 * 8; b0 = *(const float4*)pbp; b1 = *(const float4*)(pbp + 4); }
+#pragma unroll
+        for (int i = 0; i < 8; ++i) {
+          int row = i * 16 + (tid >> 4);
+          float v[8];
+          ld8(sC + row * LDC + c8 * 8, v);
+          const u32x4 gq = gqa[i];
+          v[0] = (v[0] + b0.x) * bf_lo(gq.x); v[1] = (v[1] + b0.y) * bf_hi(gq.x);
+          v[2] = (v[2] + b0.z) * bf_lo(gq.y); v[3] = (v[3] + b0.w) * bf_hi(gq.y);
+          v[4] = (v[4] + b1.x) * bf_lo(gq.z); v[5] = (v[5] + b1.y) * bf_hi(gq.z);
+          v[6] = (v[6] + b1.z) * bf_lo(gq.w); v[7] = (v[7] + b1.w) * bf_hi(gq.w);
+          u32x4* dp = (u32x4*)(dstt + (size_t)row * 1024 + c8 * 8);
+          {
+            const u32x4 o = oa[i];
+            v[0] += bf_lo(o.x); v[1] += bf_hi(o.x); v[2] += bf_lo(o.y); v[3] += bf_hi(o.y);
+            v[4] += bf_lo(o.z); v[5] += bf_hi(o.z); v[6] += bf_lo(o.w); v[7] += bf_hi(o.w);
+          }
+          *dp = pack8(v);
+        }
+      }
+    }
+  }
+}
+
+DI void phase_x1(const Params& p, char* smem) {
+  const int tid = threadIdx.x;
+  PANEL_PTRS
+  const int xcd = blockIdx.x & 7, slot = blockIdx.x >> 3, nslots = gridDim.x >> 3;
+  for (int g = slot; g < 128 * 8; g += nslots) {
+    const int pc = g >> 6, rr_ = g & 63;
+    const int nt = rr_ >> 3, panel = xcd * 128 + pc * 8 + (rr_ & 7);
+    const int tbase = panel * 128;
+    f32x16 acc[2][2];
+    zero_acc(acc);
+    gemm_tile(MIX + (size_t)tbase * 1024, 1024, Wout + (size_t)(nt * 128) * 1024, 1024, 1024, acc, smem);
+    const int c8 = tid & 15;
+    float4 xa[8], xb[8];
+#pragma unroll
+    for (int i = 0; i < 8; ++i) {
+      const float* xr = xrow_ptr(p, tbase + i * 16 + (tid >> 4)) + nt * 128 + c8 * 8;
+      xa[i] = *(const float4*)xr; xb[i] = *(const float4*)(xr + 4);
+    }
+    SB_();
+    acc_to_lds(acc, sC);
+#pragma unroll
+    for (int i = 0; i < 8; ++i) {
+      int row = i * 16 + (tid >> 4);
+      int t = tbase + row;
+      float v[8];
+      ld8(sC + row * LDC + c8 * 8, v);
+      float* od = p.out + (size_t)t * 1024 + nt * 128 + c8 * 8;
+      *(float4*)od = make_float4(v[0] + xa[i].x, v[1] + xa[i].y, v[2] + xa[i].z, v[3] + xa[i].w);
+      *(float4*)(od + 4) = make_float4(v[4] + xb[i].x, v[5] + xb[i].y, v[6] + xb[i].z, v[7] + xb[i].w);
+    }
+  }
+}
+
+DI void phase_xn2(const Params& p) {
+  bf16_t* H = (bf16_t*)(p.ws + OFF_H);
+  const int lane = threadIdx.x & 63;
+  for (int t = blockIdx.x * 4 + (threadIdx.x >> 6); t < T_TOK; t += gridDim.x * 4) {
+    const float* xr = p.out + (size_t)t * 1024;
+    float4 v[4];
+    float ss = 0.f;
+#pragma unroll
+    for (int i = 0; i < 4; ++i) {
+      v[i] = *(const float4*)(xr + i * 256 + lane * 4);
+      ss += v[i].x * v[i].x + v[i].y * v[i].y + v[i].z * v[i].z + v[i].w * v[i].w;
+    }
+    ss = wave_sum(ss);
+    float rstd = rsqrtf(ss * (1.0f / 1024.0f) + 1e-6f);
+#pragma unroll
+    for (int i = 0; i < 4; ++i) {
+      float4 g = *(const float4*)(p.norm2_g + i * 256 + lane * 4);
+      u32x2 o;
+      o.x = pack_bf16(v[i].x * rstd * g.x, v[i].y * rstd * g.y);
+      o.y = pack_bf16(v[i].z * rstd * g.z, v[i].w * rstd * g.w);
+      *(u32x2*)(H + (size_t)t * 1024 + i * 256 + lane * 4) = o;
+    }
+  }
+}
+
+DI void phase_peerq(const Params& p, char* smem) {
+  const int tid = threadIdx.x, lane = tid & 63, w = tid >> 6;
+  PANEL_PTRS
   const int li16 = lane & 15, rg = lane >> 4, gbase = lane & 48;
   const unsigned pabp = slot_ab(li16 * 4) | (slot_ab(li16 * 4 + 1) << 8) | (slot_ab(li16 * 4 + 2) << 16) | (slot_ab(li16 * 4 + 3) << 24);
-  for (int panel = blockIdx.x; panel < NPANEL; panel += gridDim.x) {
+  const int xcd = blockIdx.x & 7, slot = blockIdx.x >> 3, nslots = gridDim.x >> 3;
+  for (int g = slot; g < 128 * 8; g += nslots) {
+    const int pc = g >> 6, rr_ = g & 63;
+    const int hd = rr_ >> 3, panel = xcd * 128 + pc * 8 + (rr_ & 7);
     const int tbase = panel * 128;
     const bf16_t* Hp = H + (size_t)tbase * 1024;
-#if PSTEPS & 1
-    __syncthreads();
-    for (int q = tid; q < 128 * 32; q += 256) {
-      int row = q >> 5, c = q & 31;
-      int t = tbase + row, hh = c >> 3;
-      float l0 = LSE[(size_t)t * 12 + hh], l1 = LSE[(size_t)t * 12 + 4 + hh], l2 = LSE[(size_t)t * 12 + 8 + hh];
-      float m = fmaxf(l0, fmaxf(l1, l2));
-      float e0 = __expf(l0 - m), e1 = __expf(l1 - m), e2 = __expf(l2 - m);
-      float is = 1.0f / (e0 + e1 + e2);
-      e0 *= is; e1 *= is; e2 *= is;
-      bf16_t* base = AOP + (size_t)t * 768 + c * 8;
-      u32x4 p0 = *(const u32x4*)base, p1 = *(const u32x4*)(base + 256), p2 = *(const u32x4*)(base + 512);
-      unsigned a0[4] = {p0.x, p0.y, p0.z, p0.w}, a1[4] = {p1.x, p1.y, p1.z, p1.w}, a2[4] = {p2.x, p2.y, p2.z, p2.w};
-      u32x4 o;
-      unsigned ov[4];
-#pragma unroll
-      for (int j = 0; j < 4; ++j) {
-        float lo = e0 * bf_lo(a0[j]) + e1 * bf_lo(a1[j]) + e2 * bf_lo(a2[j]);
-        float hi = e0 * bf_hi(a0[j]) + e1 * bf_hi(a1[j]) + e2 * bf_hi(a2[j]);
-        ov[j] = pack_bf16(lo, hi);
-      }
-      o.x = ov[0]; o.y = ov[1]; o.z = ov[2]; o.w = ov[3];
-      *(u32x4*)base = o;
-    }
-    __syncthreads();
-#endif
-#if PSTEPS & 2
-    for (int pass = 0; pass < 2; ++pass) {
-      for (int nt = 0; nt < 8; ++nt) {
-        const int c8 = tid & 15;
-        {
-          f32x16 acc[2][2];
-          zero_acc(acc);
-          gemm_tile(Hp, 1024, Win + (size_t)(3328 + pass * 1024 + nt * 128) * 1024, 1024, 1024, acc, smem);
-          acc_to_lds(acc, sC);
-          const float* bgp = p.b_gate + pass * 1024 + nt * 128 + c8 * 8;
-          float4 b0 = *(const float4*)bgp, b1 = *(const float4*)(bgp + 4);
-#pragma unroll 2
-          for (int i = 0; i < 8; ++i) {
-            int row = i * 16 + (tid >> 4);
-            float v[8];
-            ld8(sC + row * LDC + c8 * 8, v);
-            v[0] = sigmoidf_(v[0] + b0.x); v[1] = sigmoidf_(v[1] + b0.y); v[2] = sigmoidf_(v[2] + b0.z); v[3] = sigmoidf_(v[3] + b0.w);
-            v[4] = sigmoidf_(v[4] + b1.x); v[5] = sigmoidf_(v[5] + b1.y); v[6] = sigmoidf_(v[6] + b1.z); v[7] = sigmoidf_(v[7] + b1.w);
-            *(u32x4*)(QP + row * 128 + c8 * 8) = pack8(v);
-          }
-        }
-        {
-          f32x16 acc[2][2];
-          zero_acc(acc);
-          {
-            const bf16_t* A2 = pass ? CA + (size_t)tbase * 512 : AOP + (size_t)tbase * 768;
-            const int lda2 = pass ? 512 : 768, K2 = pass ? 512 : 256;
-            const bf16_t* B2 = pass ? Pw + (size_t)(nt * 128) * 512 : Wup + (size_t)(nt * 128) * 256;
-            gemm_tile(A2, lda2, B2, K2, K2, acc, smem);
-          }
-          acc_to_lds(acc, sC);
-          bf16_t* dstt = MIX + (size_t)tbase * 1024 + nt * 128;
-          float4 b0 = make_float4(0.f, 0.f, 0.f, 0.f), b1 = b0;
-          if (pass) { const float* pbp = p.conv_pw_b + nt * 128 + c8 * 8; b0 = *(const float4*)pbp; b1 = *(const float4*)(pbp + 4); }
-#pragma unroll 2
-          for (int i = 0; i < 8; ++i) {
-            int row = i * 16 + (tid >> 4);
-            float v[8];
-            ld8(sC + row * LDC + c8 * 8, v);
-            u32x4 g = *(const u32x4*)(QP + row * 128 + c8 * 8);
-            v[0] = (v[0] + b0.x) * bf_lo(g.x); v[1] = (v[1] + b0.y) * bf_hi(g.x);
-            v[2] = (v[2] + b0.z) * bf_lo(g.y); v[3] = (v[3] + b0.w) * bf_hi(g.y);
-            v[4] = (v[4] + b1.x) * bf_lo(g.z); v[5] = (v[5] + b1.y) * bf_hi(g.z);
-            v[6] = (v[6] + b1.z) * bf_lo(g.w); v[7] = (v[7] + b1.w) * bf_hi(g.w);
-            u32x4* dp = (u32x4*)(dstt + (size_t)row * 1024 + c8 * 8);
-            if (pass) {
-              u32x4 o = *dp;
-              v[0] += bf_lo(o.x); v[1] += bf_hi(o.x); v[2] += bf_lo(o.y); v[3] += bf_hi(o.y);
-              v[4] += bf_lo(o.z); v[5] += bf_hi(o.z); v[6] += bf_lo(o.w); v[7] += bf_hi(o.w);
-            }
-            *dp = pack8(v);
-          }
-        }
-      }
-    }
-#endif
-#if PSTEPS & 4
-    if (tid < 128) srs[tid] = 0.f;
-    for (int nt = 0; nt < 8; ++nt) {
-      f32x16 acc[2][2];
-#ifndef GEMM_REP
-#define GEMM_REP 1
-#endif
 #pragma unroll 1
-      for (int rep = 0; rep < GEMM_REP; ++rep) {
-        zero_acc(acc);
-        gemm_tile(MIX + (size_t)tbase * 1024, 1024, Wout + (size_t)(nt * 128) * 1024, 1024, 1024, acc, smem);
-      }
-      acc_to_lds(acc, sC);
-      const int c8 = tid & 15;
-#pragma unroll 2
-      for (int i = 0; i < 8; ++i) {
-        int row = i * 16 + (tid >> 4);
-        int t = tbase + row;
-        float v[8];
-        ld8(sC + row * LDC + c8 * 8, v);
-        const float* xr = xrow_ptr(p, t) + nt * 128 + c8 * 8;
-        float4 xa = *(const float4*)xr, xb = *(const float4*)(xr + 4);
-        v[0] += xa.x; v[1] += xa.y; v[2] += xa.z; v[3] += xa.w;
-        v[4] += xb.x; v[5] += xb.y; v[6] += xb.z; v[7] += xb.w;
-        float* od = p.out + (size_t)t * 1024 + nt * 128 + c8 * 8;
-        *(float4*)od = make_float4(v[0], v[1], v[2], v[3]);
-        *(float4*)(od + 4) = make_float4(v[4], v[5], v[6], v[7]);
-        float sq = 0.f;
-#pragma unroll
-        for (int j = 0; j < 8; ++j) sq += v[j] * v[j];
-        sq += __shfl_xor(sq, 1); sq += __shfl_xor(sq, 2); sq += __shfl_xor(sq, 4); sq += __shfl_xor(sq, 8);
-        if (c8 == 0) srs[row] += sq;
-      }
-    }
-    __syncthreads();
-    if (tid < 128) srs[tid] = rsqrtf(srs[tid] * (1.0f / 1024.0f) + 1e-6f);
-    __syncthreads();
-#endif
-#if PSTEPS & 8
-    for (int q = tid; q < 128 * 128; q += 256) {
-      int row = q >> 7, c = q & 127;
-      int t = tbase + row;
-      float rs = srs[row];
-      const float* xs = p.out + (size_t)t * 1024 + c * 8;
-      float4 xa = *(const float4*)xs, xb = *(const float4*)(xs + 4);
-      float4 ga = *(const float4*)(p.norm2_g + c * 8), gb = *(const float4*)(p.norm2_g + c * 8 + 4);
-      float v[8] = {xa.x * rs * ga.x, xa.y * rs * ga.y, xa.z * rs * ga.z, xa.w * rs * ga.w,
-                    xb.x * rs * gb.x, xb.y * rs * gb.y, xb.z * rs * gb.z, xb.w * rs * gb.w};
-      *(u32x4*)(H + (size_t)t * 1024 + c * 8) = pack8(v);
-    }
-    __syncthreads();
-#endif
-  }
-  __syncthreads();
-  for (int panel = blockIdx.x; panel < NPANEL; panel += gridDim.x) {
-    const int tbase = panel * 128;
-    const bf16_t* Hp = H + (size_t)tbase * 1024;
-#if PSTEPS & 16
-    for (int hd = 0; hd < 8; ++hd) {
-      for (int c = 0; c < 2; ++c) {
+    for (int c = 0; c < 2; ++c) {
+      {
         f32x16 acc[2][2];
         zero_acc(acc);
         gemm_tile(Hp, 1024, Wq + (size_t)((hd * 2 + c) * 128) * 1024, 1024, 1024, acc, smem);
         acc_to_lds(acc, sC);
         store_tile_bf16(sC, QP, 128);
         __syncthreads();
+      }
+      {
+        f32x16 acc[2][2];
         zero_acc(acc);
-        gemm_tile(QP, 128, Keys + (size_t)(hd * 2 + c) * 128 * 128, 128, 128, acc, smem);
+        gemm_tile_s(QP, 128, Keys + (size_t)(hd * 2 + c) * 128 * 128, 128, 128, acc, smem);
         acc_to_lds(acc, sC);
+      }
 #ifndef TOPK_REP
 #define TOPK_REP 1
 #endif
@@ -828,9 +893,7 @@
             ((float*)(rowp + 1024))[hd * 16 + li16] = e / es;
           }
         }
-      }
-    }
-#endif
+    }
   }
 }
 
@@ -839,7 +902,6 @@
   return __builtin_amdgcn_fdot2_f32_bf16(__builtin_bit_cast(bf16v2, a), __builtin_bit_cast(bf16v2, b), c, false);
 }
 #define FMA2(a, b, c) __builtin_elementwise_fma((a), (b), (c))
-#define SB_() __builtin_amdgcn_sched_barrier(0)
 #define CVT8(w, hi) __builtin_amdgcn_cvt_pk_f32_fp8((int)(w), (hi))
 DI void peer_load_u(const unsigned char* UB, const int* idl, int ch, int sub, int li, u32x4 (&buf)[4][4]) {
 #pragma unroll
@@ -902,6 +964,7 @@
   __builtin_amdgcn_wave_barrier();
   __builtin_amdgcn_fence(__ATOMIC_ACQUIRE, "wavefront");
 }
+template <int MODE>
 DI void phase_peer(const Params& p, char* smem, bool dummy) {
   const int tid = threadIdx.x, lane = tid & 63, w = tid >> 6, sub = lane >> 4, li = lane & 15;
   const bf16_t* XN = (const bf16_t*)(p.ws + OFF_H);
@@ -915,12 +978,15 @@
     const int t = __builtin_amdgcn_readfirstlane(t0);
     const int* ids = (const int*)(AOPc + (size_t)t * 1536 + 512);
     const float* gw = (const float*)(AOPc + (size_t)t * 1536 + 1024);
+    float* CBt = (float*)(p.ws + OFF_CB) + (size_t)t * 128;
     wave_lds_sync();
     {
       const int i0 = ids[lane], i1 = ids[64 + lane];
-      const float g0 = gw[lane], g1 = gw[64 + lane];
-      idl[lane] = i0; idl[64 + lane] = i1; gwl[lane] = g0; gwl[64 + lane] = g1;
-    }
+      idl[lane] = i0; idl[64 + lane] = i1;
+      if (MODE != 2) { const float g0 = gw[lane], g1 = gw[64 + lane]; gwl[lane] = g0; gwl[64 + lane] = g1; }
+      else { const float c0 = CBt[lane], c1 = CBt[64 + lane]; cbuf[lane] = c0; cbuf[64 + lane] = c1; }
+    }
+    if (MODE != 2) {
     f32v2 xf[4][8];
     {
       const u32x4* xrow = (const u32x4*)(XN + (size_t)t * 1024);
@@ -951,7 +1017,9 @@
         SB_();
       }
     }
+    }
     wave_lds_sync();
+    if (MODE == 1) { CBt[lane] = cbuf[lane]; CBt[64 + lane] = cbuf[64 + lane]; continue; }
     f32v2 o2[8];
 #pragma unroll
     for (int i = 0; i < 8; ++i) o2[i] = f32v2{0.f, 0.f};
@@ -1008,12 +1076,23 @@
     phase_inproj(p, smem); grid.sync();
     phase_mixers(p, smem); grid.sync();
   }
+  if (PROBE_DUP & 4) { phase_prep(p, smem); grid.sync(); phase_inproj(p, smem); grid.sync(); }
+  if (PROBE_DUP & 8) { phase_prep(p, smem); grid.sync(); }
   if (lo <= 0 && 0 < hi) { if (PHASE_MASK & 1) phase_prep(p, smem); if (1 < hi) grid.sync(); }
   if (lo <= 1 && 1 < hi) { if (PHASE_MASK & 2) phase_inproj(p, smem); if (2 < hi) grid.sync(); }
   if (lo <= 2 && 2 < hi) { if (PHASE_MASK & 4) phase_mixers(p, smem); if (3 < hi) grid.sync(); }
-  if (lo <= 3 && 3 < hi) { if (PHASE_MASK & 8) phase_panel(p, smem); if (4 < hi) grid.sync(); }
-  if (PROBE_DUP & 2) { phase_peer(p, smem, true); grid.sync(); }
-  if (lo <= 4 && 4 < hi) { if (PHASE_MASK & 16) phase_peer(p, smem, false); }
+  if (lo <= 3 && 3 < hi) {
+    if (PHASE_MASK & 8) {
+      phase_combine(p); grid.sync();
+      phase_mixed(p, smem); grid.sync();
+      phase_x1(p, smem); grid.sync();
+      phase_xn2(p); grid.sync();
+      phase_peerq(p, smem);
+    }
+    if (4 < hi) grid.sync();
+  }
+  if (PROBE_DUP & 2) { phase_peer<0>(p, smem, true); grid.sync(); }
+  if (lo <= 4 && 4 < hi) { if (PHASE_MASK & 16) { phase_peer<1>(p, smem, false); grid.sync(); phase_peer<2>(p, smem, false); } }
 }
 
 extern "C" void kernel_launch(void* const* d_in, const int* in_sizes, int n_in, void* d_out, int out_size,
```

After: 9.625 ms. 8.2% less time.
